# Optimization experiments

Hardware: AMD Instinct MI355X
Metric: run time of the kernel (lower is better)

The kernel has to match this reference:

```python
"""Two consecutive layers of a chunk-causal hybrid streaming encoder, evaluated for two request groups that share the same parameters.

Layer i uses token mixer (i mod 2): layer 0 = DSA-style sparse attention (a lightweight token indexer picks the top-k admissible keys per query, which are gathered and attended with softmax plus a shared T5 relative-position bias); layer 1 = stick-breaking attention (sigmoid breaks, log-space cumulative sums, strictly causal, no positional encoding). Every layer: x <- LN(alpha*x + mixer(x)); x <- LN(alpha*x + sqrelu_mlp(x)); x <- x + sigmoid(x Wg) * (p[i] Wp).

Inputs:
  x_prompt (BATCH, SEQ, D_MODEL), x_sample (DEC_BATCH, DEC_SEQ, D_MODEL)
  cache_k_a, cache_v_a (N_LAYERS_A, DEC_BATCH, PAST_LEN, N_KV_A, HEAD_DIM)
  cache_kidx_a (N_LAYERS_A, DEC_BATCH, PAST_LEN, IDX_DIM)
  cache_k_b, cache_v_b (N_LAYERS_B, DEC_BATCH, PAST_LEN, N_HEADS_B, HEAD_DIM)
  p_prompt (DEPTH, BATCH, SEQ, PLE_DIM), p_sample (DEPTH, DEC_BATCH, DEC_SEQ, PLE_DIM)
  weights (see setup_inputs)

Output tuple:
  y_prompt (BATCH, SEQ, D_MODEL), y_sample (DEC_BATCH, DEC_SEQ, D_MODEL),
  new_k_a_prompt, new_v_a_prompt (N_LAYERS_A, BATCH, SEQ, N_KV_A, HEAD_DIM),
  new_kidx_a_prompt (N_LAYERS_A, BATCH, SEQ, IDX_DIM),
  new_k_b_prompt, new_v_b_prompt (N_LAYERS_B, BATCH, SEQ, N_HEADS_B, HEAD_DIM),
  new_k_a_sample, new_v_a_sample (N_LAYERS_A, DEC_BATCH, DEC_SEQ, N_KV_A, HEAD_DIM),
  new_kidx_a_sample (N_LAYERS_A, DEC_BATCH, DEC_SEQ, IDX_DIM),
  new_k_b_sample, new_v_b_sample (N_LAYERS_B, DEC_BATCH, DEC_SEQ, N_HEADS_B, HEAD_DIM)
"""
import math
import jax
import jax.numpy as jnp
from jax import lax

D_MODEL = 2048
BATCH = 2
SEQ = 8192
DEPTH = 2
DEC_BATCH = 16
DEC_SEQ = 64
PAST_LEN = 4096

CHUNK = 64
Q_BLOCK = 128
N_MIXERS = 2
N_LAYERS_A = (DEPTH + N_MIXERS - 1) // N_MIXERS
N_LAYERS_B = DEPTH // N_MIXERS
HEAD_DIM = 128
N_HEADS_A = D_MODEL // HEAD_DIM
N_KV_A = 4
GROUP_A = N_HEADS_A // N_KV_A
N_IDX_HEADS = 16
IDX_DIM = 128
TOPK_MAX = 256
REL_BUCKETS = 32
REL_MAX_DIST = 128
N_HEADS_B = D_MODEL // HEAD_DIM
D_FF = 4 * D_MODEL
PLE_DIM = 256
LN_EPS = 1e-5
DEEPNORM_ALPHA = (2 * DEPTH) ** 0.25
DEEPNORM_BETA = (8 * DEPTH) ** -0.25
NEG_INF = -1e30
WIDTHS_A = (N_HEADS_A * HEAD_DIM, N_KV_A * HEAD_DIM, N_KV_A * HEAD_DIM,
            N_IDX_HEADS * IDX_DIM, IDX_DIM, N_IDX_HEADS)
SPLIT_A = [sum(WIDTHS_A[:i + 1]) for i in range(len(WIDTHS_A) - 1)]
D_IN_A = sum(WIDTHS_A)
D_IN_B = 3 * N_HEADS_B * HEAD_DIM


def layer_norm(x, g, b):
    xf = x.astype(jnp.float32)
    mu = jnp.mean(xf, axis=-1, keepdims=True)
    var = jnp.mean(jnp.square(xf - mu), axis=-1, keepdims=True)
    y = (xf - mu) * lax.rsqrt(var + LN_EPS)
    return (y * g.astype(jnp.float32) + b.astype(jnp.float32)).astype(x.dtype)


def t5_bucket(rel):
    nb = REL_BUCKETS // 2
    n = -rel
    ret = jnp.where(n < 0, nb, 0)
    n = jnp.abs(n)
    max_exact = nb // 2
    nf = jnp.maximum(n, 1).astype(jnp.float32)
    large = max_exact + (jnp.log(nf / max_exact) / math.log(REL_MAX_DIST / max_exact)
                         * (nb - max_exact)).astype(jnp.int32)
    large = jnp.minimum(large, nb - 1)
    return ret + jnp.where(n < max_exact, n, large)


def dsa_project(x, w_in):
    B, T, _ = x.shape
    q, k, v, qi, ki, wi = jnp.split(x @ w_in, SPLIT_A, axis=-1)
    q = q.reshape(B, T, N_KV_A, GROUP_A, HEAD_DIM)
    k = k.reshape(B, T, N_KV_A, HEAD_DIM)
    v = v.reshape(B, T, N_KV_A, HEAD_DIM)
    qi = qi.reshape(B, T, N_IDX_HEADS, IDX_DIM)
    return q, k, v, qi, ki, wi


def dsa_attend(q, qi, wi, q_pos, k_all, v_all, ki_all, topk, rel_bias):
    B, Tq = q.shape[0], q.shape[1]
    S = k_all.shape[1]
    rel = jax.nn.relu(jnp.einsum('bthd,bsd->bths', qi, ki_all).astype(jnp.float32) * IDX_DIM ** -0.5)
    w = wi.astype(jnp.float32) * N_IDX_HEADS ** -0.5
    score = jnp.einsum('bth,bths->bts', w, rel)
    k_pos = jnp.arange(S, dtype=jnp.int32)
    admissible = (k_pos[None, :] // CHUNK) <= (q_pos[:, None] // CHUNK)
    score = jnp.where(admissible[None], score, NEG_INF)
    _, idx = lax.top_k(score, topk)
    valid = (idx // CHUNK) <= (q_pos[None, :, None] // CHUNK)
    bidx = jnp.arange(B)[:, None, None]
    k_sel = k_all[bidx, idx]
    v_sel = v_all[bidx, idx]
    logits = jnp.einsum('btkgd,btskd->btkgs', q, k_sel).astype(jnp.float32) * HEAD_DIM ** -0.5
    bias = rel_bias[t5_bucket(idx - q_pos[None, :, None])].astype(jnp.float32)
    bias = bias.reshape(B, Tq, topk, N_KV_A, GROUP_A).transpose(0, 1, 3, 4, 2)
    logits = jnp.where(valid[:, :, None, None, :], logits + bias, NEG_INF)
    p = jax.nn.softmax(logits, axis=-1).astype(v_all.dtype)
    o = jnp.einsum('btkgs,btskd->btkgd', p, v_sel)
    return o.reshape(B, Tq, N_HEADS_A * HEAD_DIM)


def to_blocks(a):
    B, T = a.shape[0], a.shape[1]
    return a.reshape((B, T // Q_BLOCK, Q_BLOCK) + a.shape[2:]).swapaxes(0, 1)


def from_blocks(o):
    nblk, B = o.shape[0], o.shape[1]
    return o.swapaxes(0, 1).reshape((B, nblk * Q_BLOCK) + o.shape[3:])


def mixer_a_prompt(x, w_in, w_out, rel_bias):
    B, T, _ = x.shape
    q, k, v, qi, ki, wi = dsa_project(x, w_in)
    topk = min(TOPK_MAX, T // 4)
    starts = jnp.arange(T // Q_BLOCK, dtype=jnp.int32) * Q_BLOCK

    def one_block(args):
        qb, qib, wib, start = args
        q_pos = start + jnp.arange(Q_BLOCK, dtype=jnp.int32)
        return dsa_attend(qb, qib, wib, q_pos, k, v, ki, topk, rel_bias)

    o = from_blocks(lax.map(one_block, (to_blocks(q), to_blocks(qi), to_blocks(wi), starts)))
    return o @ w_out, k, v, ki


def mixer_a_sample(x, cache_k, cache_v, cache_ki, w_in, w_out, rel_bias):
    B, n, _ = x.shape
    P = cache_k.shape[1]
    q, k, v, qi, ki, wi = dsa_project(x, w_in)
    k_all = jnp.concatenate([cache_k, k], axis=1)
    v_all = jnp.concatenate([cache_v, v], axis=1)
    ki_all = jnp.concatenate([cache_ki, ki], axis=1)
    topk = min(TOPK_MAX, (P + n) // 4)
    q_pos = P + jnp.arange(n, dtype=jnp.int32)
    o = dsa_attend(q, qi, wi, q_pos, k_all, v_all, ki_all, topk, rel_bias)
    return o @ w_out, k, v, ki


def sb_project(x, w_in):
    B, T, _ = x.shape
    q, k, v = jnp.split(x @ w_in, 3, axis=-1)
    shp = (B, T, N_HEADS_B, HEAD_DIM)
    return q.reshape(shp), k.reshape(shp), v.reshape(shp)


def sb_attend(q, k_all, v_all, q_pos):
    B, Tq = q.shape[0], q.shape[1]
    S = k_all.shape[1]
    z = jnp.einsum('bthd,bshd->bhts', q, k_all).astype(jnp.float32) * HEAD_DIM ** -0.5
    k_pos = jnp.arange(S, dtype=jnp.int32)
    m = k_pos[None, :] < q_pos[:, None]
    log_1m = jnp.where(m, jax.nn.log_sigmoid(-z), 0.0)
    later = lax.cumsum(log_1m, axis=3, reverse=True) - log_1m
    a = jnp.where(m, jnp.exp(jax.nn.log_sigmoid(z) + later), 0.0).astype(v_all.dtype)
    o = jnp.einsum('bhts,bshd->bthd', a, v_all)
    return o.reshape(B, Tq, N_HEADS_B * HEAD_DIM)


def mixer_b_prompt(x, w_in, w_out):
    B, T, _ = x.shape
    q, k, v = sb_project(x, w_in)
    starts = jnp.arange(T // Q_BLOCK, dtype=jnp.int32) * Q_BLOCK

    def one_block(args):
        qb, start = args
        q_pos = start + jnp.arange(Q_BLOCK, dtype=jnp.int32)
        return sb_attend(qb, k, v, q_pos)

    o = from_blocks(lax.map(one_block, (to_blocks(q), starts)))
    return o @ w_out, k, v


def mixer_b_sample(x, cache_k, cache_v, w_in, w_out):
    B, n, _ = x.shape
    P = cache_k.shape[1]
    q, k, v = sb_project(x, w_in)
    k_all = jnp.concatenate([cache_k, k], axis=1)
    v_all = jnp.concatenate([cache_v, v], axis=1)
    q_pos = P + jnp.arange(n, dtype=jnp.int32)
    o = sb_attend(q, k_all, v_all, q_pos)
    return o @ w_out, k, v


def finish_layer(x, mix, p_i, ln1g, ln1b, ln2g, ln2b, wu, wd, wp, wg):
    x = layer_norm(DEEPNORM_ALPHA * x + mix, ln1g, ln1b)
    h = jnp.square(jax.nn.relu(x @ wu)) @ wd
    x = layer_norm(DEEPNORM_ALPHA * x + h, ln2g, ln2b)
    return x + jax.nn.sigmoid(x @ wg) * (p_i @ wp)


def setup_inputs(seed: int = 0) -> dict:
    key = jax.random.key(seed)
    ks = jax.random.split(key, 22)

    def nrm(k, shape, scale=1.0):
        return jax.random.normal(k, shape, jnp.float32) * scale

    hd_a = N_HEADS_A * HEAD_DIM
    hd_b = N_HEADS_B * HEAD_DIM
    return {
        'x_prompt': nrm(ks[0], (BATCH, SEQ, D_MODEL)),
        'x_sample': nrm(ks[1], (DEC_BATCH, DEC_SEQ, D_MODEL)),
        'cache_k_a': nrm(ks[2], (N_LAYERS_A, DEC_BATCH, PAST_LEN, N_KV_A, HEAD_DIM)),
        'cache_v_a': nrm(ks[3], (N_LAYERS_A, DEC_BATCH, PAST_LEN, N_KV_A, HEAD_DIM)),
        'cache_kidx_a': nrm(ks[4], (N_LAYERS_A, DEC_BATCH, PAST_LEN, IDX_DIM)),
        'cache_k_b': nrm(ks[5], (N_LAYERS_B, DEC_BATCH, PAST_LEN, N_HEADS_B, HEAD_DIM)),
        'cache_v_b': nrm(ks[6], (N_LAYERS_B, DEC_BATCH, PAST_LEN, N_HEADS_B, HEAD_DIM)),
        'p_prompt': nrm(ks[7], (DEPTH, BATCH, SEQ, PLE_DIM)),
        'p_sample': nrm(ks[8], (DEPTH, DEC_BATCH, DEC_SEQ, PLE_DIM)),
        'rel_bias': nrm(ks[9], (REL_BUCKETS, N_HEADS_A), 0.5),
        'w_in_a': nrm(ks[10], (N_LAYERS_A, D_MODEL, D_IN_A), D_MODEL ** -0.5),
        'w_out_a': nrm(ks[11], (N_LAYERS_A, hd_a, D_MODEL), DEEPNORM_BETA * hd_a ** -0.5),
        'w_in_b': nrm(ks[12], (N_LAYERS_B, D_MODEL, D_IN_B), D_MODEL ** -0.5),
        'w_out_b': nrm(ks[13], (N_LAYERS_B, hd_b, D_MODEL), DEEPNORM_BETA * hd_b ** -0.5),
        'ln1_g': 1.0 + nrm(ks[14], (DEPTH, D_MODEL), 0.01),
        'ln1_b': nrm(ks[15], (DEPTH, D_MODEL), 0.01),
        'ln2_g': 1.0 + nrm(ks[16], (DEPTH, D_MODEL), 0.01),
        'ln2_b': nrm(ks[17], (DEPTH, D_MODEL), 0.01),
        'w_up': nrm(ks[18], (DEPTH, D_MODEL, D_FF), D_MODEL ** -0.5),
        'w_down': nrm(ks[19], (DEPTH, D_FF, D_MODEL), DEEPNORM_BETA * D_FF ** -0.5),
        'w_ple': nrm(ks[20], (DEPTH, PLE_DIM, D_MODEL), PLE_DIM ** -0.5),
        'w_ple_gate': nrm(ks[21], (DEPTH, D_MODEL, D_MODEL), D_MODEL ** -0.5),
    }


def reference(x_prompt, x_sample, cache_k_a, cache_v_a, cache_kidx_a, cache_k_b, cache_v_b,
              p_prompt, p_sample, rel_bias, w_in_a, w_out_a, w_in_b, w_out_b,
              ln1_g, ln1_b, ln2_g, ln2_b, w_up, w_down, w_ple, w_ple_gate):
    xp, xs = x_prompt, x_sample
    ka_p, va_p, kia_p, kb_p, vb_p = [], [], [], [], []
    ka_s, va_s, kia_s, kb_s, vb_s = [], [], [], [], []
    for i in range(DEPTH):
        j = i // N_MIXERS
        if i % N_MIXERS == 0:
            mix_p, k_new, v_new, ki_new = mixer_a_prompt(xp, w_in_a[j], w_out_a[j], rel_bias)
            ka_p.append(k_new)
            va_p.append(v_new)
            kia_p.append(ki_new)
            mix_s, k_new, v_new, ki_new = mixer_a_sample(xs, cache_k_a[j], cache_v_a[j], cache_kidx_a[j],
                                                         w_in_a[j], w_out_a[j], rel_bias)
            ka_s.append(k_new)
            va_s.append(v_new)
            kia_s.append(ki_new)
        else:
            mix_p, k_new, v_new = mixer_b_prompt(xp, w_in_b[j], w_out_b[j])
            kb_p.append(k_new)
            vb_p.append(v_new)
            mix_s, k_new, v_new = mixer_b_sample(xs, cache_k_b[j], cache_v_b[j], w_in_b[j], w_out_b[j])
            kb_s.append(k_new)
            vb_s.append(v_new)
        xp = finish_layer(xp, mix_p, p_prompt[i], ln1_g[i], ln1_b[i], ln2_g[i], ln2_b[i],
                          w_up[i], w_down[i], w_ple[i], w_ple_gate[i])
        xs = finish_layer(xs, mix_s, p_sample[i], ln1_g[i], ln1_b[i], ln2_g[i], ln2_b[i],
                          w_up[i], w_down[i], w_ple[i], w_ple_gate[i])
    return (xp, xs,
            jnp.stack(ka_p), jnp.stack(va_p), jnp.stack(kia_p), jnp.stack(kb_p), jnp.stack(vb_p),
            jnp.stack(ka_s), jnp.stack(va_s), jnp.stack(kia_s), jnp.stack(kb_s), jnp.stack(vb_s))
```

## Files before the change

### kernel.hip

```cpp
#include <hip/hip_runtime.h>
#include <cstdio>
#include <cstdint>
#ifndef MK_PER_PHASE
#define MK_PER_PHASE 0
#endif
#ifndef MK_PH_MASK
#define MK_PH_MASK 0xffffffffu
#endif
constexpr int NWAVES = 8, NTHREADS = 512;
constexpr int DM = 2048, SEQ = 8192, MP = 16384, DECB = 16, DECS = 64, MS = 1024, MT = 17408, PAST = 4096, SALL = 4160;
constexpr int NINA = 5264, NINA_PAD = 5376, NINB = 6144, DFF = 8192, PLE = 256, HD = 128, KVW = 512, TOPK = 256;
constexpr float LN_EPS = 1e-5f, ALPHA = 1.41421356237309515f;
constexpr float QK_SCALE = 0.08838834764831845f;
constexpr float WI_SCALE = 0.25f * 0.08838834764831845f;
constexpr int NPH = 19;

constexpr size_t O_Y = 0;
constexpr size_t O_KAP = (size_t)MT * DM, O_VAP = O_KAP + (size_t)MP * KVW, O_KIP = O_VAP + (size_t)MP * KVW;
constexpr size_t O_KBP = O_KIP + (size_t)MP * HD, O_VBP = O_KBP + (size_t)MP * DM;
constexpr size_t O_KAS = O_VBP + (size_t)MP * DM, O_VAS = O_KAS + (size_t)MS * KVW, O_KIS = O_VAS + (size_t)MS * KVW;
constexpr size_t O_KBS = O_KIS + (size_t)MS * HD, O_VBS = O_KBS + (size_t)MS * DM, O_END = O_VBS + (size_t)MS * DM;
static_assert(O_END == 127008768, "d_out layout");

constexpr size_t MiB = 1u << 20;
constexpr size_t WS_CTL = 0, CTL_ZERO_BYTES = 1 * MiB;
constexpr size_t WS_WINA = 2 * MiB, WS_WOUTA = 23 * MiB, WS_WINB = 31 * MiB, WS_WOUTB = 55 * MiB, WS_WUP = 63 * MiB, WS_WDOWN = 127 * MiB, WS_WG = 191 * MiB, WS_WP = 207 * MiB;
constexpr size_t WS_PB = 210 * MiB, WS_XB = 228 * MiB, WS_X1B = 296 * MiB, WS_X2B = 364 * MiB, WS_QB = 432 * MiB, WS_OB = 500 * MiB, WS_QIB = 568 * MiB;
constexpr size_t WS_KAP = 636 * MiB, WS_VAP = 652 * MiB, WS_KAS = 668 * MiB, WS_VAS = 733 * MiB, WS_KIP = 798 * MiB, WS_KIS = 802 * MiB, WS_WI = 819 * MiB;
constexpr size_t WS_IDX = 821 * MiB, WS_CNT = 838 * MiB, WS_RES = 840 * MiB, WS_Y0 = 976 * MiB, WS_PW = 1112 * MiB, WS_H = 1248 * MiB;
constexpr size_t WS_SCP = 1248 * MiB  , WS_SCS = 1760 * MiB, WS_PART = 1778 * MiB  , WS_END = 1842 * MiB;
static_assert(WS_WINA + (size_t)NINA_PAD * DM * 2 <= WS_WOUTA && WS_PB + (size_t)2 * MT * PLE * 2 <= WS_XB && WS_XB + (size_t)MT * DM * 2 <= WS_X1B && WS_KAS + (size_t)DECB * SALL * KVW * 2 <= WS_VAS
              && WS_KIS + (size_t)DECB * SALL * HD * 2 <= WS_WI && WS_WI + (size_t)MT * 16 * 4 <= WS_IDX && WS_IDX + (size_t)MT * TOPK * 4 <= WS_CNT && WS_RES + (size_t)MT * DM * 4 <= WS_Y0
              && WS_H + (size_t)MT * DFF * 2 <= WS_SCS && WS_SCP + (size_t)MP * SEQ * 4 <= WS_SCS && WS_SCS + (size_t)MS * SALL * 4 <= WS_PART && WS_PART + (size_t)8 * MS * DM * 4 <= WS_END, "d_ws map");
constexpr size_t WS_KBB = WS_QIB, WS_VBB = WS_KAP;
static_assert(WS_VBB + (size_t)MT * DM * 2 <= WS_KIP, "VBB overlay");
constexpr size_t D_VBB = (WS_VBB - WS_KBB) / 2;
constexpr size_t D_VAP = (WS_VAP - WS_KAP) / 2, D_KAS = (WS_KAS - WS_KAP) / 2, D_VAS = (WS_VAS - WS_KAP) / 2, D_KIS = (WS_KIS - WS_KIP) / 2;
constexpr int CW_BAR = 4096;
constexpr int CW_QSB = 8448;
constexpr int CW_QSC = 8192;

constexpr int RING_BYTES = 135168;
constexpr int LDSCTL_OFF = RING_BYTES, MISC_OFF = LDSCTL_OFF + 320;
constexpr int LDS_BYTES = 147456;
static_assert(MISC_OFF + 128 <= LDS_BYTES, "LDS map");

#define GAS __attribute__((address_space(1)))
#define LAS __attribute__((address_space(3)))
typedef unsigned short bf16;
typedef unsigned v4u __attribute__((ext_vector_type(4)));
typedef unsigned v2u __attribute__((ext_vector_type(2)));
typedef float f32x4 __attribute__((ext_vector_type(4)));
typedef float f32x2 __attribute__((ext_vector_type(2)));
typedef float f32x16 __attribute__((ext_vector_type(16)));
typedef short bf16x8 __attribute__((ext_vector_type(8)));
typedef __bf16 bf16x2_t __attribute__((ext_vector_type(2)));
#define LDS_WAIT() asm volatile("s_waitcnt lgkmcnt(0)" ::: "memory")
#define VM_WAIT() asm volatile("s_waitcnt vmcnt(0)" ::: "memory")
__device__ __forceinline__ unsigned pk2(float lo, float hi) { f32x2 v = {lo, hi}; bf16x2_t b = __builtin_convertvector(v, bf16x2_t); return __builtin_bit_cast(unsigned, b); }
__device__ __forceinline__ float bf_lo(unsigned w) { return __uint_as_float(w << 16); }
__device__ __forceinline__ float bf_hi(unsigned w) { return __uint_as_float(w & 0xffff0000u); }
__device__ __forceinline__ float dot2bf(unsigned a, unsigned b, float c) { return __builtin_amdgcn_fdot2_f32_bf16(__builtin_bit_cast(bf16x2_t, a), __builtin_bit_cast(bf16x2_t, b), c, false); }
namespace pg8 {
#define PG8_LAS __attribute__((address_space(3)))
typedef unsigned short bf16_t;
typedef short bf16x8 __attribute__((ext_vector_type(8)));
typedef float f32x4 __attribute__((ext_vector_type(4)));
typedef unsigned u32x4 __attribute__((ext_vector_type(4)));
constexpr int BM = 256, BK = 64, HALF = 128, HTB = HALF * BK * 2  , STAGE_BYTES = 8 * HTB, NXCD = 8, WGM = 8;

__host__ __device__ __forceinline__ int lds_byte(int r, int c) { const int st = (r >> 4) * 2 + (c >> 5), rr = r & 15, cc = c & 31, ob = rr * 64 + cc * 2; return st * 1024 + (ob ^ (((ob >> 9) & 1) << 5)); }
__host__ __device__ __forceinline__ void stage_rc(int b, int& R, int& C) { const int st = b / 1024, sb = b % 1024, swz = sb ^ (((sb >> 9) & 1) << 5); R = (st >> 1) * 16 + swz / 64; C = (st & 1) * 32 + (swz % 64) / 2; }
__host__ __device__ __forceinline__ int perm32(int rho) { const int n = rho >> 4, i = rho & 15; return 8 * (i >> 2) + 4 * n + (i & 3); }

struct Unit { int pm, pn, ks; };
struct Gemm { const bf16_t* A; const bf16_t* Bt; int M, N, K, ld; };

struct StaticOrder {
    int nM, nN, nwg, G, c;
    __host__ __device__ void init(int M, int N, int G_, int c_) { nM = M / BM; nN = N / BM; nwg = nM * nN; G = G_; c = c_; }
    __host__ __device__ bool next(int i, Unit& u) const {
        const long L = (long)i * G + c; if (L >= nwg) return false;
        int wgid = (int)L; { const int q = nwg / NXCD, r = nwg % NXCD, xcd = wgid % NXCD, off = wgid / NXCD; wgid = (xcd < r ? xcd * (q + 1) : r * (q + 1) + (xcd - r) * q) + off; }
        const int nig = WGM * nN, gid = wgid / nig, fm = gid * WGM, gsz = (nM - fm) < WGM ? (nM - fm) : WGM;
        u.pm = fm + ((wgid % nig) % gsz); u.pn = (wgid % nig) / gsz; u.ks = 0; return true;
    }
    __device__ __forceinline__ void a_ready(const Unit&) const {}
    __device__ __forceinline__ void done(const Unit&) const {}
};

__device__ __forceinline__ unsigned cvt_pk_bf16(float lo, float hi) { unsigned r; asm volatile("v_cvt_pk_bf16_f32 %0, %1, %2" : "=v"(r) : "v"(lo), "v"(hi)); return r; }
typedef float f32x2 __attribute__((ext_vector_type(2)));
__device__ __forceinline__ void st_bf16x8(bf16_t* p, const f32x4& a, const f32x4& b) { u32x4 w; w.x = ::pk2(a[0], a[1]); w.y = ::pk2(a[2], a[3]); w.z = ::pk2(b[0], b[1]); w.w = ::pk2(b[2], b[3]); *(u32x4*)p = w; }
__device__ __forceinline__ void st_f32x8(float* p, const f32x4& a, const f32x4& b) { *(f32x4*)p = a; *(f32x4*)(p + 4) = b; }
#define PG8_EPI_LOOP(...) \
    _Pragma("unroll") for (int ai = 0; ai < 2; ++ai) _Pragma("unroll") for (int m = 0; m < 4; ++m) { const int row = u.pm * BM + ai * HALF + wr * 64 + m * 16 + fr; \
        _Pragma("unroll") for (int bj = 0; bj < 2; ++bj) { const int cl = bj * HALF + wc * 32 + 8 * fq; const f32x4 v0 = acc[ai][bj][m][0], v1 = acc[ai][bj][m][1]; __VA_ARGS__ } }
#define PG8_EPI_LOOP_F(...) \
    _Pragma("unroll") for (int ai = 0; ai < 2; ++ai) _Pragma("unroll") for (int m = 0; m < 4; ++m) { const int row = u.pm * BM + ai * HALF + wr * 64 + m * 16 + fr; \
        _Pragma("unroll") for (int bj = 0; bj < 2; ++bj) { const int cl = bj * HALF + wc * 32 + 8 * fq; const f32x4 v0 = acc[ai][bj][m][0], v1 = acc[ai][bj][m][1]; __VA_ARGS__ } asm volatile("" ::: "memory"); }

struct EpiInA {
    static constexpr bool PERM = true, AFTER_DRAIN = false;
    bf16_t *Q, *QI, *KAP, *KIP; float* WI; float* out;
    __device__ __forceinline__ void operator()(const f32x4 (&acc)[2][2][4][2], const Unit& u, int wr, int wc, int fr, int fq) const {
        const int pn = u.pn; const bool samp = u.pm >= 64;
        float* fb = nullptr; bf16_t* bb; int ld; bool remap = false;
        if (pn < 8) { bb = Q + pn * BM; ld = ::DM; }
        else if (pn < 12) { const bool isv = pn >= 10; const int c0 = (pn & 1) * BM; ld = ::KVW; remap = samp;
            fb = out + (samp ? (isv ? ::O_VAS : ::O_KAS) - (size_t)::MP * ::KVW : (isv ? ::O_VAP : ::O_KAP)) + c0;
            bb = KAP + (samp ? (isv ? ::D_VAS : ::D_KAS) : (isv ? ::D_VAP : (size_t)0)) + c0; }
        else if (pn < 20) { bb = QI + (pn - 12) * BM; ld = ::DM; }
        else { ld = ::HD; remap = samp; fb = out + (samp ? ::O_KIS - (size_t)::MP * ::HD : ::O_KIP); bb = KIP + (samp ? ::D_KIS : (size_t)0); }
        PG8_EPI_LOOP(
            const int rs = row - ::MP; const size_t brow = remap ? ((size_t)(rs >> 6) * ::SALL + ::PAST + (rs & 63)) : (size_t)row;
            if (pn == 20 && cl >= 128) { if (cl < 144) st_f32x8(WI + (size_t)row * 16 + (cl - 128), v0 * ::WI_SCALE, v1 * ::WI_SCALE); }
            else { if (fb) st_f32x8(fb + (size_t)row * ld + cl, v0, v1); st_bf16x8(bb + brow * ld + cl, v0, v1); }
        )
    }
};
struct EpiInB {
    static constexpr bool PERM = true, AFTER_DRAIN = false;
    bf16_t* Q; bf16_t* KBB; float* out;
    __device__ __forceinline__ void operator()(const f32x4 (&acc)[2][2][4][2], const Unit& u, int wr, int wc, int fr, int fq) const {
        const int pn = u.pn; const bool samp = u.pm >= 64; const bool isv = pn >= 16;
        float* fb = nullptr; bf16_t* bb;
        if (pn < 8) bb = Q + pn * BM;
        else { const int c0 = (pn & 7) * BM; bb = KBB + (isv ? ::D_VBB : (size_t)0) + c0; fb = out + (samp ? (isv ? ::O_VBS : ::O_KBS) - (size_t)::MP * ::DM : (isv ? ::O_VBP : ::O_KBP)) + c0; }
        PG8_EPI_LOOP(
            if (fb) st_f32x8(fb + (size_t)row * ::DM + cl, v0, v1);
            st_bf16x8(bb + (size_t)row * ::DM + cl, v0, v1);
        )
    }
};
struct EpiResid {
    static constexpr bool PERM = true, AFTER_DRAIN = false;
    const float* x; float* RES;
    __device__ __forceinline__ void operator()(const f32x4 (&acc)[2][2][4][2], const Unit& u, int wr, int wc, int fr, int fq) const {
        const int pn = u.pn;
        PG8_EPI_LOOP_F(
            const size_t off = (size_t)row * ::DM + pn * BM + cl; const f32x4 x0 = *(const f32x4*)(x + off), x1 = *(const f32x4*)(x + off + 4);
            st_f32x8(RES + off, x0 * ::ALPHA + v0, x1 * ::ALPHA + v1);
        )
    }
};
struct EpiPart {
    static constexpr bool PERM = true, AFTER_DRAIN = false;
    float* PART;
    __device__ __forceinline__ void operator()(const f32x4 (&acc)[2][2][4][2], const Unit& u, int wr, int wc, int fr, int fq) const {
        const int pn = u.pn; float* base = PART + (size_t)u.ks * ::MS * ::DM;
        PG8_EPI_LOOP( st_f32x8(base + (size_t)(row - ::MP) * ::DM + pn * BM + cl, v0, v1); )
    }
};
struct SplitOrder {
    int G, c;
    __device__ __forceinline__ bool next(int i, Unit& u) const { const int L = i * G + c; if (L >= 256) return false; u.pm = 64 + (L & 3); u.pn = (L >> 2) & 7; u.ks = L >> 5; return true; }
    __device__ __forceinline__ void a_ready(const Unit&) const {}
    __device__ __forceinline__ void done(const Unit&) const {}
};
struct EpiSqRelu {
    static constexpr bool PERM = true, AFTER_DRAIN = false;
    bf16_t* H;
    __device__ __forceinline__ void operator()(const f32x4 (&acc)[2][2][4][2], const Unit& u, int wr, int wc, int fr, int fq) const {
        const int pn = u.pn;
        PG8_EPI_LOOP(
            f32x4 a = __builtin_elementwise_max(v0, (f32x4){0.f, 0.f, 0.f, 0.f}), b = __builtin_elementwise_max(v1, (f32x4){0.f, 0.f, 0.f, 0.f});
            st_bf16x8(H + (size_t)row * ::DFF + pn * BM + cl, a * a, b * b);
        )
    }
};
struct EpiStoreF32 {
    static constexpr bool PERM = true, AFTER_DRAIN = false;
    float* C;
    __device__ __forceinline__ void operator()(const f32x4 (&acc)[2][2][4][2], const Unit& u, int wr, int wc, int fr, int fq) const {
        const int pn = u.pn;
        PG8_EPI_LOOP( st_f32x8(C + (size_t)row * ::DM + pn * BM + cl, v0, v1); )
    }
};
struct EpiGate {
    static constexpr bool PERM = true, AFTER_DRAIN = false;
    const float* X2; const float* PW; float* Y; bf16_t* YB;
    __device__ __forceinline__ f32x4 sig(const f32x4& v) const { f32x4 r;
#pragma unroll
        for (int i = 0; i < 4; ++i) r[i] = __builtin_amdgcn_rcpf(1.0f + __expf(-v[i])); return r; }
    __device__ __forceinline__ void operator()(const f32x4 (&acc)[2][2][4][2], const Unit& u, int wr, int wc, int fr, int fq) const {
        const int pn = u.pn;
        PG8_EPI_LOOP_F(
            const size_t off = (size_t)row * ::DM + pn * BM + cl;
            const f32x4 y0 = *(const f32x4*)(X2 + off) + sig(v0) * *(const f32x4*)(PW + off), y1 = *(const f32x4*)(X2 + off + 4) + sig(v1) * *(const f32x4*)(PW + off + 4);
            st_f32x8(Y + off, y0, y1); if (YB) st_bf16x8(YB + off, y0, y1);
        )
    }
};
template <class Epi, class Sched, bool ALIGN_EPI = false, bool SP2 = false>
__device__ __forceinline__ void gemm_phase(PG8_LAS unsigned char* lds, const Gemm g, const Sched& S, const Epi& E) {
    const int tid = threadIdx.x, wid = __builtin_amdgcn_readfirstlane(tid >> 6), lane = tid & 63, wr = wid >> 2, wc = wid & 3, fr = lane & 15, fq = lane >> 4;
    const int K = g.ld, nt = g.K / BK;
    const size_t kslice = (size_t)g.K * 2;
    unsigned voffA[2], voffB[2];
#pragma unroll
    for (int i = 0; i < 2; ++i) { int R, C; stage_rc(tid * 16 + i * 8192, R, C); const int Rb = Epi::PERM ? ((R & ~31) + perm32(R & 31)) : R;
        voffA[i] = (unsigned)(R * K + C) * 2u; voffB[i] = (unsigned)(Rb * K + C) * 2u; }
    const size_t kstep = (size_t)(BK * 2);
    const size_t hstep = (size_t)HALF * K * 2;
    const size_t tstep = 2 * hstep;
    const unsigned ldsw = (unsigned)wid * 1024u;
    const int aoff = lds_byte(wr * 64 + fr, fq * 8), boff = lds_byte(wc * 32 + fr, fq * 8);
#define PG8_SA(b, h) (((b) * 2 + (h)) * HTB)
#define PG8_SB(b, h) ((4 + (b) * 2 + (h)) * HTB)
#define PG8_STAGE(bufoff, gbase, voff) do { _Pragma("unroll") for (int _i = 0; _i < 2; ++_i) \
        __builtin_amdgcn_global_load_lds((const unsigned*)((const char*)(gbase) + (voff)[_i]), (PG8_LAS unsigned*)(lds + (bufoff) + ldsw + _i * 8192), 16, 0, 0); } while (0)
#define PG8_LDA(dst, b, h) do { _Pragma("unroll") for (int m = 0; m < 4; ++m) _Pragma("unroll") for (int k = 0; k < 2; ++k) dst[m][k] = *(const PG8_LAS bf16x8*)(lds + PG8_SA(b, h) + aoff + m * 2048 + k * 1024); } while (0)
#define PG8_LDB(dst, b, h) do { _Pragma("unroll") for (int n = 0; n < 2; ++n) _Pragma("unroll") for (int k = 0; k < 2; ++k) dst[n][k] = *(const PG8_LAS bf16x8*)(lds + PG8_SB(b, h) + boff + n * 2048 + k * 1024); } while (0)
#define PG8_MMA(ai, bj, At, Bt) do { __builtin_amdgcn_s_setprio(1); _Pragma("unroll") for (int m = 0; m < 4; ++m) _Pragma("unroll") for (int n = 0; n < 2; ++n) _Pragma("unroll") for (int k = 0; k < 2; ++k) \
        acc[ai][bj][m][n] = __builtin_amdgcn_mfma_f32_16x16x32_bf16(Bt[n][k], At[m][k], acc[ai][bj][m][n], 0, 0, 0); __builtin_amdgcn_s_setprio(0); } while (0)
#define PG8_WAIT_V(n) asm volatile("s_waitcnt vmcnt(" #n ")" ::: "memory")
#define PG8_WAIT_L(n) asm volatile("s_waitcnt lgkmcnt(" #n ")" ::: "memory")
#define PG8_BAR __builtin_amdgcn_s_barrier()
#define PG8_SCHED __builtin_amdgcn_sched_barrier(0)
    Unit cur, nxt; int ui = 0;
    if (!S.next(0, cur)) return;
    f32x4 acc[2][2][4][2];
#pragma unroll
    for (int a = 0; a < 2; ++a)
#pragma unroll
        for (int b = 0; b < 2; ++b)
#pragma unroll
            for (int m = 0; m < 4; ++m)
#pragma unroll
                for (int n = 0; n < 2; ++n) acc[a][b][m][n] = (f32x4){0.f, 0.f, 0.f, 0.f};
    bf16x8 At[4][2], B0[2][2], B1[2][2];
    const char* cA = (const char*)g.A + (size_t)cur.pm * tstep + cur.ks * kslice; const char* cB = (const char*)g.Bt + (size_t)cur.pn * tstep + cur.ks * kslice;
    S.a_ready(cur);
    if constexpr (SP2) {
        PG8_STAGE(PG8_SB(0, 0), cB, voffB); PG8_STAGE(PG8_SB(0, 1), cB + hstep, voffB); PG8_STAGE(PG8_SA(0, 0), cA, voffA); PG8_STAGE(PG8_SA(0, 1), cA + hstep, voffA);
        if (wr == 1) PG8_BAR;
        PG8_WAIT_V(2); PG8_BAR;
        PG8_STAGE(PG8_SB(1, 0), cB + kstep, voffB); PG8_STAGE(PG8_SA(1, 0), cA + kstep, voffA); PG8_STAGE(PG8_SB(1, 1), cB + hstep + kstep, voffB);
        PG8_WAIT_V(6); PG8_BAR;
    } else {
        PG8_STAGE(PG8_SB(0, 0), cB, voffB); PG8_STAGE(PG8_SA(0, 0), cA, voffA); PG8_STAGE(PG8_SB(0, 1), cB + hstep, voffB); PG8_STAGE(PG8_SA(0, 1), cA + hstep, voffA);
        if (wr == 1) PG8_BAR;
        PG8_WAIT_V(4); PG8_BAR;
        PG8_STAGE(PG8_SB(1, 0), cB + kstep, voffB); PG8_STAGE(PG8_SA(1, 0), cA + kstep, voffA); PG8_STAGE(PG8_SB(1, 1), cB + hstep + kstep, voffB);
        PG8_WAIT_V(6); PG8_BAR;
    }
    for (;;) {
        const bool has_next = S.next(ui + 1, nxt);
        const char* nA = has_next ? (const char*)g.A + (size_t)nxt.pm * tstep + nxt.ks * kslice : cA; const char* nB = has_next ? (const char*)g.Bt + (size_t)nxt.pn * tstep + nxt.ks * kslice : cB;
        for (int t = 0; t < nt; t += 2) {
            const bool last = (t == nt - 2);
            const char* a1 = cA + (size_t)(t + 1) * kstep;
            const char* a2 = last ? nA : cA + (size_t)(t + 2) * kstep; const char* b2 = last ? nB : cB + (size_t)(t + 2) * kstep;
            const char* a3 = a2 + kstep; const char* b3 = b2 + kstep;
            if (last && has_next) S.a_ready(nxt);
            if constexpr (SP2) {
            PG8_LDB(B0, 0, 0); PG8_LDB(B1, 0, 1); PG8_SCHED; PG8_LDA(At, 0, 0); PG8_STAGE(PG8_SA(1, 1), a1 + hstep, voffA);
            PG8_WAIT_V(8); PG8_WAIT_L(0); PG8_BAR; PG8_MMA(0, 0, At, B0); PG8_MMA(0, 1, At, B1); PG8_BAR; PG8_SCHED;
            PG8_LDA(At, 0, 1); PG8_STAGE(PG8_SB(0, 0), b2, voffB); PG8_STAGE(PG8_SB(0, 1), b2 + hstep, voffB); PG8_STAGE(PG8_SA(0, 0), a2, voffA);
            PG8_WAIT_V(8); PG8_WAIT_L(0); PG8_BAR; PG8_MMA(1, 0, At, B0); PG8_MMA(1, 1, At, B1); PG8_BAR; PG8_SCHED;
            PG8_LDB(B0, 1, 0); PG8_LDB(B1, 1, 1); PG8_SCHED; PG8_LDA(At, 1, 0); PG8_STAGE(PG8_SA(0, 1), a2 + hstep, voffA);
            PG8_WAIT_V(8); PG8_WAIT_L(0); PG8_BAR; PG8_MMA(0, 0, At, B0); PG8_MMA(0, 1, At, B1); PG8_BAR; PG8_SCHED;
            PG8_LDA(At, 1, 1); PG8_STAGE(PG8_SB(1, 0), b3, voffB); PG8_STAGE(PG8_SB(1, 1), b3 + hstep, voffB); PG8_STAGE(PG8_SA(1, 0), a3, voffA);
            PG8_WAIT_V(8); PG8_WAIT_L(0); PG8_BAR; PG8_MMA(1, 0, At, B0); PG8_MMA(1, 1, At, B1); PG8_BAR; PG8_SCHED;
            } else {
            PG8_LDB(B0, 0, 0); PG8_SCHED; PG8_LDA(At, 0, 0); PG8_STAGE(PG8_SA(1, 1), a1 + hstep, voffA);
            PG8_WAIT_L(8); PG8_BAR; PG8_WAIT_L(0); PG8_MMA(0, 0, At, B0); PG8_BAR; PG8_SCHED;
            PG8_LDB(B1, 0, 1); PG8_STAGE(PG8_SB(0, 0), b2, voffB);
            PG8_BAR; PG8_WAIT_L(0); PG8_MMA(0, 1, At, B1); PG8_BAR;
            PG8_LDA(At, 0, 1); PG8_STAGE(PG8_SA(0, 0), a2, voffA);
            PG8_BAR; PG8_WAIT_L(0); PG8_MMA(1, 0, At, B0); PG8_BAR; PG8_SCHED;
            PG8_STAGE(PG8_SB(0, 1), b2 + hstep, voffB);
            PG8_WAIT_V(6); PG8_BAR; PG8_MMA(1, 1, At, B1); PG8_BAR;
            PG8_LDB(B0, 1, 0); PG8_SCHED; PG8_LDA(At, 1, 0); PG8_STAGE(PG8_SA(0, 1), a2 + hstep, voffA);
            PG8_WAIT_L(8); PG8_BAR; PG8_WAIT_L(0); PG8_MMA(0, 0, At, B0); PG8_BAR; PG8_SCHED;
            PG8_LDB(B1, 1, 1); PG8_STAGE(PG8_SB(1, 0), b3, voffB);
            PG8_BAR; PG8_WAIT_L(0); PG8_MMA(0, 1, At, B1); PG8_BAR;
            PG8_LDA(At, 1, 1); PG8_STAGE(PG8_SA(1, 0), a3, voffA);
            PG8_BAR; PG8_WAIT_L(0); PG8_MMA(1, 0, At, B0); PG8_BAR; PG8_SCHED;
            PG8_STAGE(PG8_SB(1, 1), b3 + hstep, voffB);
            PG8_WAIT_V(6); PG8_BAR; PG8_MMA(1, 1, At, B1); PG8_BAR;
            }
        }
        if constexpr (ALIGN_EPI) { if (wr == 0) PG8_BAR; }
        if constexpr (!Epi::AFTER_DRAIN) { E(acc, cur, wr, wc, fr, fq); S.done(cur); }
        if (!has_next) break;
#pragma unroll
        for (int a = 0; a < 2; ++a)
#pragma unroll
            for (int b = 0; b < 2; ++b)
#pragma unroll
                for (int m = 0; m < 4; ++m)
#pragma unroll
                    for (int n = 0; n < 2; ++n) acc[a][b][m][n] = (f32x4){0.f, 0.f, 0.f, 0.f};
        cur = nxt; cA = nA; cB = nB; ++ui;
        if constexpr (ALIGN_EPI) { if (wr == 1) PG8_BAR; }
    }
    PG8_WAIT_V(0);
    if constexpr (!ALIGN_EPI) { if (wr == 0) PG8_BAR; }
    PG8_BAR;
    if constexpr (Epi::AFTER_DRAIN) { E.fused(acc, cur, wr, wc, fr, fq, lds, wid, lane); S.done(cur); }
#undef PG8_SA
#undef PG8_SB
#undef PG8_STAGE
#undef PG8_LDA
#undef PG8_LDB
#undef PG8_MMA
#undef PG8_WAIT_V
#undef PG8_WAIT_L
#undef PG8_BAR
#undef PG8_SCHED
}
}
#define XB_TMO      128
#define XB_XCNT(j)  (256  + 64 * (j))
#define XB_XSUB(j)  (1280 + 64 * (j))
#define XB_XGEN(j)  (2304 + 64 * (j))
#define XB_TOP      3328
#define XB_TOPGEN   3392
#define XCD_BAR_WORDS 3456
#define XB_SPIN_CAP (1u << 18)

__device__ __forceinline__ unsigned xb_ld(unsigned* p)              { return __hip_atomic_load(p, __ATOMIC_RELAXED, __HIP_MEMORY_SCOPE_AGENT); }
__device__ __forceinline__ unsigned xb_add(unsigned* p, unsigned v) { return __hip_atomic_fetch_add(p, v, __ATOMIC_RELAXED, __HIP_MEMORY_SCOPE_AGENT); }
__device__ __forceinline__ unsigned xb_xcc_id() { return (unsigned)__builtin_amdgcn_s_getreg((3 << 11) | 20) & 0xFu; }
#define XB_SPIN(cond, bar) do { unsigned _sp = 0; while (cond) { __builtin_amdgcn_s_sleep(1); \
    if ((++_sp & 255u) == 0u) { if (xb_ld(&(bar)[XB_TMO])) break; if (_sp > XB_SPIN_CAP) { atomicAdd(&(bar)[XB_TMO], 1u); break; } } } } while (0)

struct XcdBarrier {
    unsigned* bar; unsigned x;
    volatile LAS unsigned* st;
};

__device__ __forceinline__ XcdBarrier xcd_barrier_post(unsigned* bar, volatile LAS unsigned* st) {
    XcdBarrier b; b.bar = bar; b.x = xb_xcc_id(); b.st = st;
    if (threadIdx.x == 0) (void)xb_add(&bar[XB_XCNT(b.x)], 1u);
    return b;
}
__device__ __forceinline__ void xcd_barrier_complete(unsigned* bar, unsigned x, unsigned& nloc, unsigned& nx) {
    const unsigned G = gridDim.x * gridDim.y * gridDim.z;
    unsigned sum, cnt, mine, sp = 0u;
    for (;;) {
        sum = 0u; cnt = 0u; mine = 0u;
#pragma unroll
        for (unsigned j = 0; j < 16; ++j) { const unsigned c = xb_ld(&bar[XB_XCNT(j)]); sum += c; cnt += (c > 0u) ? 1u : 0u; mine = (j == x) ? c : mine; }
        if (sum == G) break;
        __builtin_amdgcn_s_sleep(1);
        if ((++sp & 255u) == 0u) { if (xb_ld(&bar[XB_TMO])) break; if (sp > XB_SPIN_CAP) { atomicAdd(&bar[XB_TMO], 1u); break; } }
    }
    nloc = mine > 0u ? mine : 1u; nx = cnt > 0u ? cnt : 1u;
}

__device__ __forceinline__ void xcd_barrier(const XcdBarrier& b) {
    asm volatile("s_waitcnt vmcnt(0)" ::: "memory");
    __syncthreads();
    if (threadIdx.x == 0) {
        unsigned* bar = b.bar;
        __builtin_amdgcn_s_waitcnt(0);
        unsigned nloc = b.st[0], nx = b.st[1];
        if (nloc == 0u) { xcd_barrier_complete(bar, b.x, nloc, nx); b.st[0] = nloc; b.st[1] = nx; }
        const unsigned old = xb_add(&bar[XB_XSUB(b.x)], 1u);
        const unsigned gen = old / nloc;
        if (old + 1u == (gen + 1u) * nloc) {
            __builtin_amdgcn_fence(__ATOMIC_RELEASE, "agent");
            asm volatile("s_waitcnt vmcnt(0)" ::: "memory");
            const unsigned og = xb_add(&bar[XB_TOP], 1u);
            const unsigned tg = og / nx;
            if (og + 1u == (tg + 1u) * nx) xb_add(&bar[XB_TOPGEN], 1u);
            else XB_SPIN(xb_ld(&bar[XB_TOPGEN]) == tg, bar);
            __builtin_amdgcn_fence(__ATOMIC_ACQUIRE, "agent");
            xb_add(&bar[XB_XGEN(b.x)], 1u);
            asm volatile("s_waitcnt vmcnt(0)" ::: "memory");
        } else {
            XB_SPIN(xb_ld(&bar[XB_XGEN(b.x)]) == gen, bar);
            __builtin_amdgcn_fence(__ATOMIC_ACQUIRE, "agent");
            asm volatile("s_waitcnt vmcnt(0)" ::: "memory");
        }
    }
    __syncthreads();
}
#ifndef MK_PROBE
#define MK_PROBE 0
#endif
#define NREP(bit) (((MK_PROBE >> (bit)) & 1) ? 2 : 1)
#define GEMM2X(call) do { call; if (NREP(0) > 1) { call; } } while (0)
#define NREP2(b1, b2) ((((MK_PROBE >> (b1)) | (MK_PROBE >> (b2))) & 1) ? 2 : 1)
#ifndef MK_GATE_PART
#define MK_GATE_PART 3
#endif
typedef GAS unsigned gu32;
#define RLX_AGENT __ATOMIC_RELAXED, __HIP_MEMORY_SCOPE_AGENT
#define MFMA32(a, b, c) __builtin_amdgcn_mfma_f32_32x32x16_bf16((a), (b), (c), 0, 0, 0)

struct Ctx { LAS unsigned char* lds; volatile LAS unsigned* MISC; int tid, lane, wave, G, bx, gw, NGW; };
__device__ __forceinline__ int crow(int r, int hi) { return (r & 3) + 8 * (r >> 2) + 4 * hi; }

constexpr int TR_PITCH = 132;
__device__ __forceinline__ void p0_transpose_item(const float* W, int K, int N, int NP, bf16* WT, LAS unsigned char* scr, int item, int lane) {
    const int nblk = NP / 64, kb = item / nblk, nb = item % nblk, k0 = 64 * kb, n0 = 64 * nb;
    const int kp = lane >> 4, n4 = lane & 15; const bool inn = n0 + 4 * n4 < N;
    f32x4 va[8], vb[8];
    const float* src = W + (size_t)(k0 + 2 * kp) * N + n0 + 4 * n4;
#pragma unroll
    for (int i = 0; i < 8; ++i) { va[i] = inn ? *(const f32x4*)(src + (size_t)(8 * i) * N) : (f32x4){0.f, 0.f, 0.f, 0.f}; vb[i] = inn ? *(const f32x4*)(src + (size_t)(8 * i + 1) * N) : (f32x4){0.f, 0.f, 0.f, 0.f}; }
#pragma unroll
    for (int i = 0; i < 8; ++i)
#pragma unroll
        for (int e = 0; e < 4; ++e) *(LAS unsigned*)(scr + (4 * n4 + e) * TR_PITCH + (8 * i + 2 * kp) * 2) = pk2(va[i][e], vb[i][e]);
    LDS_WAIT();
    const int nr = lane >> 3, c = lane & 7;
#pragma unroll
    for (int j = 0; j < 8; ++j) { const int n = 8 * j + nr; const LAS unsigned* s = (const LAS unsigned*)(scr + n * TR_PITCH + 16 * c);
        v4u o; o.x = s[0]; o.y = s[1]; o.z = s[2]; o.w = s[3];
        *(v4u*)(WT + (size_t)(n0 + n) * K + k0 + 8 * c) = o; }
    LDS_WAIT();
}
__device__ __forceinline__ void transpose_job(const Ctx& C, const float* W, int K, int N, int NP, bf16* WT) {
    LAS unsigned char* scr = C.lds + C.wave * 16384;
    const int nitems = (K / 64) * (NP / 64);
    for (int it = C.gw; it < nitems; it += C.NGW) p0_transpose_item(W, K, N, NP, WT, scr, it, C.lane);
}
__device__ __forceinline__ void cvt_job(const Ctx& C, const float* src, bf16* dst, int nseg, int seglen, size_t sstride, size_t dstride) {
    const int vps = seglen / 8; const long total = (long)nseg * vps; const long NGT = (long)C.G * NTHREADS;
    for (long i0 = (long)C.bx * NTHREADS + C.tid; i0 < total; i0 += 4 * NGT) {
        f32x4 a[4], b[4]; size_t doff[4]; bool ok[4];
#pragma unroll
        for (int u = 0; u < 4; ++u) { const long i = i0 + u * NGT; ok[u] = i < total; const long ii = ok[u] ? i : i0; const int seg = (int)(ii / vps), off = (int)(ii % vps) * 8;
            a[u] = *(const f32x4*)(src + seg * sstride + off); b[u] = *(const f32x4*)(src + seg * sstride + off + 4); doff[u] = seg * dstride + off; }
#pragma unroll
        for (int u = 0; u < 4; ++u) if (ok[u]) { v4u o; o.x = pk2(a[u].x, a[u].y); o.y = pk2(a[u].z, a[u].w); o.z = pk2(b[u].x, b[u].y); o.w = pk2(b[u].z, b[u].w); *(v4u*)(dst + doff[u]) = o; }
    }
}

__device__ __forceinline__ float wave_sum(float v) {
#pragma unroll
    for (int o = 1; o < 64; o <<= 1) v += __shfl_xor(v, o);
    return v;
}
__device__ __forceinline__ void ln_phase(const Ctx& C, float* RES, bf16* XO, const float* g, const float* b, const float* xs, const float* PART) {
    for (int row = C.gw; row < MT; row += C.NGW) {
        f32x4* xr = (f32x4*)(RES + (size_t)row * DM) + C.lane;
        f32x4 v[8]; float s = 0.f;
        if (row < MP) {
#pragma unroll
            for (int j = 0; j < 8; ++j) v[j] = xr[64 * j];
        } else {
            const f32x4* xp = (const f32x4*)(xs + (size_t)row * DM) + C.lane;
#pragma unroll
            for (int j = 0; j < 8; ++j) v[j] = xp[64 * j] * ALPHA;
#pragma unroll 2
            for (int ks = 0; ks < 8; ++ks) { const f32x4* pp = (const f32x4*)(PART + ((size_t)ks * MS + (row - MP)) * DM) + C.lane;
#pragma unroll
                for (int j = 0; j < 8; ++j) v[j] += pp[64 * j]; }
        }
#pragma unroll
        for (int j = 0; j < 8; ++j) s += (v[j].x + v[j].y) + (v[j].z + v[j].w);
        const float mean = wave_sum(s) * (1.f / DM); float s2 = 0.f;
#pragma unroll
        for (int j = 0; j < 8; ++j) { v[j] = v[j] - mean; s2 += (v[j].x * v[j].x + v[j].y * v[j].y) + (v[j].z * v[j].z + v[j].w * v[j].w); }
        const float rstd = 1.f / sqrtf(wave_sum(s2) * (1.f / DM) + LN_EPS);
        v2u* o8 = (v2u*)(XO + (size_t)row * DM) + C.lane;
#pragma unroll
        for (int j = 0; j < 8; ++j) { const f32x4 gg = ((const f32x4*)g)[C.lane + 64 * j], bb = ((const f32x4*)b)[C.lane + 64 * j]; const f32x4 y = v[j] * rstd * gg + bb;
            xr[64 * j] = y; v2u w; w.x = pk2(y.x, y.y); w.y = pk2(y.z, y.w); o8[64 * j] = w; }
    }
}

constexpr int SC_QPITCH = 4112, SC_NITEMS = 160 + 2304;
__device__ __forceinline__ void scores_phase(const Ctx& C, unsigned* qhead, const bf16* QIB, const bf16* KIP, const bf16* KIS, const float* WI, float* SCP, float* SCS) {
    const int q = C.lane & 31, hh = C.lane >> 5;
    for (;;) {
        if (C.tid == 0) C.MISC[0] = __hip_atomic_fetch_add(qhead, 1u, RLX_AGENT);
        __syncthreads();
        int id = (int)C.MISC[0];
        __syncthreads();
        if (id >= SC_NITEMS) break;
        int row0, nk, ch, stride; const bf16* KI; float* SC;
        if (id < 160) { const int qt = id / 5; ch = id % 5; const int rs0 = qt * 32, b = rs0 >> 6; row0 = MP + rs0; KI = KIS + (size_t)b * SALL * HD; nk = SALL; SC = SCS + (size_t)rs0 * SALL; stride = SALL; }
        else { id -= 160; int k = 7; while (id >= 64 * (k + 1)) { id -= 64 * (k + 1); --k; }
            const int per = 4 * (k + 1), ci = id / per, rem = id % per, c = 16 * k + 15 - ci, tile4 = rem / (k + 1); ch = rem % (k + 1);
            const int b = tile4 >> 1, t0 = c * 64 + (tile4 & 1) * 32; row0 = b * SEQ + t0; KI = KIP + (size_t)b * SEQ * HD; nk = 64 * (c + 1); SC = SCP + (size_t)row0 * SEQ; stride = SEQ; }
        const int s_begin = ch * 1024, nkc = (nk - s_begin) < 1024 ? (nk - s_begin) : 1024, ntiles = nkc >> 5;
#pragma unroll 4
        for (int i = 0; i < 16; ++i) { const int p = C.tid + NTHREADS * i, qq = p >> 8, off = (p & 255) * 16;
            const v4u v = *(const v4u*)((const char*)QIB + (size_t)(row0 + qq) * (DM * 2) + off); *(LAS v4u*)(C.lds + qq * SC_QPITCH + off) = v; }
        LAS float* wl = (LAS float*)(C.lds + 32 * SC_QPITCH);
        { const int qq = C.tid >> 4, h2 = C.tid & 15; wl[qq * 17 + h2] = WI[(size_t)(row0 + qq) * 16 + h2]; }
        __syncthreads();
        const LAS unsigned char* qb = C.lds + q * SC_QPITCH + hh * 16;
        for (int ti = C.wave; ti < ntiles; ti += NWAVES) {
            const int s0 = s_begin + ti * 32;
            const bf16* kp = KI + (size_t)(s0 + q) * HD + 8 * hh;
            bf16x8 kf[8];
#pragma unroll
            for (int kk = 0; kk < 8; ++kk) kf[kk] = *(const bf16x8*)(kp + 16 * kk);
            f32x16 acc;
#pragma unroll
            for (int r = 0; r < 16; ++r) acc[r] = 0.f;
#pragma unroll 2
            for (int h = 0; h < 16; ++h) {
                f32x16 c; const float wh = wl[q * 17 + h];
#pragma unroll
                for (int r = 0; r < 16; ++r) c[r] = 0.f;
#pragma unroll
                for (int kk = 0; kk < 8; ++kk) { const bf16x8 bq = *(const LAS bf16x8*)(qb + h * 256 + kk * 32); c = MFMA32(kf[kk], bq, c); }
#pragma unroll
                for (int r = 0; r < 16; ++r) acc[r] += wh * __builtin_fmaxf(c[r], 0.f);
            }
            float* sp = SC + (size_t)q * stride + s0 + 4 * hh;
#pragma unroll
            for (int g = 0; g < 4; ++g) *(f32x4*)(sp + 8 * g) = (f32x4){acc[4 * g], acc[4 * g + 1], acc[4 * g + 2], acc[4 * g + 3]};
        }
        __syncthreads();
    }
}

__device__ __forceinline__ unsigned tokey(float f) { const unsigned u = __float_as_uint(f); return (u & 0x80000000u) ? ~u : (u | 0x80000000u); }
__device__ __forceinline__ void select_phase(const Ctx& C, const float* SCP, const float* SCS, int* IDX, int* CNT) {
    LAS unsigned* hist = (LAS unsigned*)(C.lds + C.wave * 1024);
    const int lane = C.lane; const unsigned long long ltm = (1ull << lane) - 1ull;
    for (int row = C.gw; row < MT; row += C.NGW) {
        int n; const float* sc;
        if (row < MP) { const int t = row & (SEQ - 1); n = 64 * ((t >> 6) + 1); sc = SCP + (size_t)row * SEQ; } else { n = SALL; sc = SCS + (size_t)(row - MP) * SALL; }
        int* ip = IDX + (size_t)row * TOPK;
        if (n <= TOPK) {
#pragma unroll
            for (int k = 0; k < 4; ++k) { const int i = lane + 64 * k; ip[i] = (i < n) ? i : 0; }
            if (lane == 0) CNT[row] = n;
            continue;
        }
        v4u kreg[32];
#pragma unroll
        for (int it = 0; it < 32; ++it) { kreg[it] = (v4u){0u, 0u, 0u, 0u};
            if ((it >> 2) * 1024 < n) { if (it * 256 + lane * 4 < n) { const f32x4 v = *(const f32x4*)(sc + it * 256 + lane * 4); kreg[it] = (v4u){tokey(v.x), tokey(v.y), tokey(v.z), tokey(v.w)}; } } }
        unsigned prefix = 0u, mask = 0u, krem = TOPK;
        for (int pass = 0; pass < 4; ++pass) {
            const int shift = 24 - 8 * pass;
            *(LAS v4u*)(hist + 4 * lane) = (v4u){0u, 0u, 0u, 0u};
            LDS_WAIT();
#pragma unroll
            for (int it = 0; it < 32; ++it) if ((it >> 2) * 1024 < n) {
#pragma unroll
                for (int e = 0; e < 4; ++e) { const unsigned key = kreg[it][e]; if ((key & mask) == prefix) __hip_atomic_fetch_add(hist + ((key >> shift) & 255u), 1u, __ATOMIC_RELAXED, __HIP_MEMORY_SCOPE_WORKGROUP); } }
            LDS_WAIT();
            const v4u hc = *(const LAS v4u*)(hist + 4 * lane);
            const unsigned tot = hc.x + hc.y + hc.z + hc.w; unsigned x = tot;
#pragma unroll
            for (int o = 1; o < 64; o <<= 1) { const unsigned y = __shfl_down(x, o); if (lane + o < 64) x += y; }
            const unsigned a3 = x - tot, a2 = a3 + hc.w, a1 = a2 + hc.z, a0 = a1 + hc.y;
            int fe = -1; unsigned fa = 0u;
            if (a3 < krem && krem <= a3 + hc.w) { fe = 3; fa = a3; } else if (a2 < krem && krem <= a2 + hc.z) { fe = 2; fa = a2; }
            else if (a1 < krem && krem <= a1 + hc.y) { fe = 1; fa = a1; } else if (a0 < krem && krem <= a0 + hc.x) { fe = 0; fa = a0; }
            const unsigned long long bal = __ballot(fe >= 0); const int src = bal ? (__ffsll((long long)bal) - 1) : 0;
            const unsigned d = (unsigned)__shfl(4 * lane + fe, src), above = (unsigned)__shfl((int)fa, src);
            krem -= above; prefix |= d << shift; mask |= 0xffu << shift;
        }
        int outc = 0, eqs = 0;
#pragma unroll
        for (int it = 0; it < 32; ++it) if ((it >> 2) * 1024 < n) {
            bool eq[4], sel[4];
#pragma unroll
            for (int e = 0; e < 4; ++e) { eq[e] = kreg[it][e] == prefix; sel[e] = kreg[it][e] > prefix; }
            const unsigned long long anyeq = __ballot(eq[0] || eq[1] || eq[2] || eq[3]);
            if (anyeq) {
                const int mine = (int)eq[0] + (int)eq[1] + (int)eq[2] + (int)eq[3];
                int below = 0, total = 0;
#pragma unroll
                for (int e = 0; e < 4; ++e) { const unsigned long long bb = __ballot(eq[e]); below += __popcll(bb & ltm); total += __popcll(bb); }
                int r = eqs + below;
#pragma unroll
                for (int e = 0; e < 4; ++e) { if (eq[e]) { if ((unsigned)r < krem) sel[e] = true; ++r; } }
                eqs += total; (void)mine;
            }
#pragma unroll
            for (int e = 0; e < 4; ++e) { const unsigned long long sb = __ballot(sel[e]); const int pos = outc + __popcll(sb & ltm); if (sel[e] && pos < TOPK) ip[pos] = it * 256 + lane * 4 + e; outc += __popcll(sb); }
        }
        if (lane == 0) CNT[row] = outc < TOPK ? outc : TOPK;
    }
}

__device__ __forceinline__ int t5_bucket(int n  ) {
    const int ret = (n < 0) ? 16 : 0; n = n < 0 ? -n : n;
    if (n < 8) return ret + n;
    const int lg = 31 - __builtin_clz((unsigned)(n * n));
    const int large = 2 + lg; return ret + (large < 15 ? large : 15);
}
__device__ __forceinline__ float dpp_quad_sum(float t) {
    t += __builtin_bit_cast(float, __builtin_amdgcn_mov_dpp(__builtin_bit_cast(int, t), 0xB1, 0xF, 0xF, true));
    t += __builtin_bit_cast(float, __builtin_amdgcn_mov_dpp(__builtin_bit_cast(int, t), 0x4E, 0xF, 0xF, true));
    return t;
}
__device__ __forceinline__ void sattn_task(int row, int g, int qpos, const bf16* Kb, const bf16* Vb, int cnt, const int* ip, const bf16* QB, bf16* OB,
                                           LAS int* idxl, LAS float* lg, const LAS float* biasl, int lane) {
#pragma unroll
    for (int k = 0; k < 4; ++k) { const int j = lane + 64 * k; const int v = ip[j]; idxl[j] = (j < cnt) ? v : 0; }
    const int kq = lane >> 2, c4 = lane & 3;
    unsigned qreg[4][16];
    { const bf16* qp = QB + (size_t)row * DM + (4 * g) * HD + 32 * c4;
#pragma unroll
      for (int hq = 0; hq < 4; ++hq)
#pragma unroll
          for (int i = 0; i < 4; ++i) { const v4u a = *(const v4u*)(qp + hq * HD + 8 * i); qreg[hq][4 * i] = a.x; qreg[hq][4 * i + 1] = a.y; qreg[hq][4 * i + 2] = a.z; qreg[hq][4 * i + 3] = a.w; } }
    LDS_WAIT();
#define SA_QK_LOAD(KD, B) do { _Pragma("unroll") for (int rr = 0; rr < 4; ++rr) { const int key = idxl[16 * (4 * (B) + rr) + kq]; const bf16* kp = Kb + (size_t)key * KVW + 32 * c4; \
        _Pragma("unroll") for (int i = 0; i < 4; ++i) KD[rr][i] = *(const v4u*)(kp + 8 * i); } } while (0)
#define SA_QK_COMP(KD, B) do { _Pragma("unroll") for (int rr = 0; rr < 4; ++rr) { float s[4]; \
        _Pragma("unroll") for (int hq = 0; hq < 4; ++hq) { float t = 0.f; \
            _Pragma("unroll") for (int i = 0; i < 4; ++i) { t = dot2bf(KD[rr][i].x, qreg[hq][4 * i], t); t = dot2bf(KD[rr][i].y, qreg[hq][4 * i + 1], t); t = dot2bf(KD[rr][i].z, qreg[hq][4 * i + 2], t); t = dot2bf(KD[rr][i].w, qreg[hq][4 * i + 3], t); } \
            s[hq] = dpp_quad_sum(t); } \
        const float sv = c4 == 0 ? s[0] : c4 == 1 ? s[1] : c4 == 2 ? s[2] : s[3]; \
        lg[(16 * (4 * (B) + rr) + kq) * 4 + c4] = sv; } } while (0)
    { v4u kdA[4][4], kdB[4][4];
      SA_QK_LOAD(kdA, 0); SA_QK_LOAD(kdB, 1); SA_QK_COMP(kdA, 0); SA_QK_LOAD(kdA, 2); SA_QK_COMP(kdB, 1); SA_QK_LOAD(kdB, 3); SA_QK_COMP(kdA, 2); SA_QK_COMP(kdB, 3); }
#undef SA_QK_LOAD
#undef SA_QK_COMP
    LDS_WAIT();
    float l[4][4];
#pragma unroll
    for (int k = 0; k < 4; ++k) { const int j = lane + 64 * k; const f32x4 l4 = *(const LAS f32x4*)(lg + 4 * j); const int key = idxl[j]; const int bk = t5_bucket(qpos - key);
        const f32x4 b4 = *(const LAS f32x4*)(biasl + bk * 16 + 4 * g); const bool valid = j < cnt;
#pragma unroll
        for (int hq = 0; hq < 4; ++hq) l[k][hq] = valid ? l4[hq] * QK_SCALE + b4[hq] : -INFINITY; }
    LDS_WAIT();
#pragma unroll
    for (int hq = 0; hq < 4; ++hq) { float m = __builtin_fmaxf(__builtin_fmaxf(l[0][hq], l[1][hq]), __builtin_fmaxf(l[2][hq], l[3][hq]));
#pragma unroll
        for (int o = 1; o < 64; o <<= 1) m = __builtin_fmaxf(m, __shfl_xor(m, o));
        float sum = 0.f;
#pragma unroll
        for (int k = 0; k < 4; ++k) { l[k][hq] = __expf(l[k][hq] - m); sum += l[k][hq]; }
        sum = wave_sum(sum); const float inv = 1.0f / sum;
#pragma unroll
        for (int k = 0; k < 4; ++k) l[k][hq] *= inv; }
#pragma unroll
    for (int k = 0; k < 4; ++k) { const int j = lane + 64 * k; *(LAS f32x4*)(lg + 4 * j) = (f32x4){l[k][0], l[k][1], l[k][2], l[k][3]}; }
    LDS_WAIT();
    const int ks = lane >> 4, dc = lane & 15;
    f32x2 o[4][4];
#pragma unroll
    for (int hq = 0; hq < 4; ++hq)
#pragma unroll
        for (int i = 0; i < 4; ++i) o[hq][i] = (f32x2){0.f, 0.f};
    const bf16* vp = Vb + 8 * dc;
#define SA_PV_LOAD(W, B) do { _Pragma("unroll") for (int u = 0; u < 16; ++u) { const int key = idxl[64 * (B) + 4 * u + ks]; W[u] = *(const v4u*)(vp + (size_t)key * KVW); } } while (0)
#define SA_PV_COMP(W, B) do { _Pragma("unroll") for (int u = 0; u < 16; ++u) { const f32x4 p4 = *(const LAS f32x4*)(lg + 4 * (64 * (B) + 4 * u + ks)); \
        const f32x2 v0 = (f32x2){bf_lo(W[u].x), bf_hi(W[u].x)}, v1 = (f32x2){bf_lo(W[u].y), bf_hi(W[u].y)}, v2 = (f32x2){bf_lo(W[u].z), bf_hi(W[u].z)}, v3 = (f32x2){bf_lo(W[u].w), bf_hi(W[u].w)}; \
        _Pragma("unroll") for (int hq = 0; hq < 4; ++hq) { const float ph = p4[hq]; o[hq][0] += ph * v0; o[hq][1] += ph * v1; o[hq][2] += ph * v2; o[hq][3] += ph * v3; } } } while (0)
    { v4u wA[16], wB[16];
      SA_PV_LOAD(wA, 0); SA_PV_LOAD(wB, 1); SA_PV_COMP(wA, 0); SA_PV_LOAD(wA, 2); SA_PV_COMP(wB, 1); SA_PV_LOAD(wB, 3); SA_PV_COMP(wA, 2); SA_PV_COMP(wB, 3); }
#undef SA_PV_LOAD
#undef SA_PV_COMP
    v4u st = (v4u){0u, 0u, 0u, 0u};
#pragma unroll
    for (int hq = 0; hq < 4; ++hq) { unsigned pk[4];
#pragma unroll
        for (int i = 0; i < 4; ++i) { float x = o[hq][i].x, y = o[hq][i].y; x += __shfl_xor(x, 16); x += __shfl_xor(x, 32); y += __shfl_xor(y, 16); y += __shfl_xor(y, 32); pk[i] = pk2(x, y); }
        if (ks == hq) st = (v4u){pk[0], pk[1], pk[2], pk[3]}; }
    *(v4u*)(OB + (size_t)row * DM + (4 * g + ks) * HD + 8 * dc) = st;
    LDS_WAIT();
}
__device__ __forceinline__ void sattn_phase(const Ctx& C, const float* rel_bias, const bf16* QB, const bf16* KAP, const bf16* VAP, const bf16* KAS, const bf16* VAS, const int* IDX, const int* CNT, bf16* OB) {
    LAS float* biasl = (LAS float*)C.lds;
    LAS int* idxl = (LAS int*)(C.lds + 2048 + C.wave * 5120); LAS float* lg = (LAS float*)(C.lds + 2048 + C.wave * 5120 + 1024);
    if (C.tid < 512) biasl[C.tid] = rel_bias[C.tid];
    __syncthreads();
    const int x8 = C.bx & 7, g = x8 & 3, par = x8 >> 2, wi = (C.bx >> 3) * NWAVES + C.wave, nw = (C.G >> 3) * NWAVES;
    for (int k = wi; k < SEQ + 512; k += nw) {
        if (k < SEQ) { const int row = par * SEQ + k;
            sattn_task(row, g, k, KAP + (size_t)par * SEQ * KVW + g * HD, VAP + (size_t)par * SEQ * KVW + g * HD, CNT[row], IDX + (size_t)row * TOPK, QB, OB, idxl, lg, biasl, C.lane); }
        else { const int j = k - SEQ, b = 2 * (j >> 6) + par, i = j & 63, row = MP + b * DECS + i;
            sattn_task(row, g, PAST + i, KAS + (size_t)b * SALL * KVW + g * HD, VAS + (size_t)b * SALL * KVW + g * HD, CNT[row], IDX + (size_t)row * TOPK, QB, OB, idxl, lg, biasl, C.lane); }
    }
}

constexpr int VT_PITCH = 320, SB_NTASK = 8192 + 512;
typedef short v4i16_t __attribute__((ext_vector_type(4)));
__device__ __forceinline__ bf16x8 pack8(const f32x4& a, const f32x4& b) { v4u w; w.x = pk2(a.x, a.y); w.y = pk2(a.z, a.w); w.z = pk2(b.x, b.y); w.w = pk2(b.z, b.w); return __builtin_bit_cast(bf16x8, w); }
__device__ __forceinline__ void sb_task(bool samp, int b, int h, int qpos0, int r0, const bf16* QB, const bf16* KBB, const bf16* VBB, const float* kcache, const float* vcache, bf16* OB, LAS unsigned char* vt, int lane) {
    const int q = lane & 31, hh = lane >> 5;
    bf16x8 qf[8];
    { const bf16* qp = QB + (size_t)(r0 + q) * DM + h * HD + 8 * hh;
#pragma unroll
      for (int kk = 0; kk < 8; ++kk) qf[kk] = *(const bf16x8*)(qp + 16 * kk); }
    f32x16 O[4];
#pragma unroll
    for (int db = 0; db < 4; ++db)
#pragma unroll
        for (int r = 0; r < 16; ++r) O[db][r] = 0.f;
    float R = 1.f; const int t = qpos0 + q;
    const int vkey = lane >> 1, vch0 = (lane & 1) * 8;
    const int rowbase = samp ? (MP + b * DECS - PAST) : b * SEQ;
    bf16x8 kf[8]; v4u vr[8]; bool have = false;
    for (int kt = qpos0 >> 5; kt >= 0; --kt) {
        const bool f32t = samp && (32 * kt < PAST);
        if (f32t) {
            const float* kl = kcache + ((size_t)(b * PAST + 32 * kt + q) * 16 + h) * HD + 8 * hh;
#pragma unroll
            for (int kk = 0; kk < 8; ++kk) { const f32x4 a = *(const f32x4*)(kl + 16 * kk), bq = *(const f32x4*)(kl + 16 * kk + 4); kf[kk] = pack8(a, bq); }
#pragma unroll
            for (int i = 0; i < 8; ++i) { const float* vl = vcache + ((size_t)(b * PAST + 32 * kt + vkey) * 16 + h) * HD + 8 * (vch0 + i); const f32x4 a = *(const f32x4*)vl, bq = *(const f32x4*)(vl + 4); vr[i] = __builtin_bit_cast(v4u, pack8(a, bq)); }
        } else if (!have) {
            const bf16* kl = KBB + (size_t)(rowbase + 32 * kt + q) * DM + h * HD + 8 * hh;
#pragma unroll
            for (int kk = 0; kk < 8; ++kk) kf[kk] = *(const bf16x8*)(kl + 16 * kk);
#pragma unroll
            for (int i = 0; i < 8; ++i) vr[i] = *(const v4u*)(VBB + (size_t)(rowbase + 32 * kt + vkey) * DM + h * HD + 8 * (vch0 + i));
        }
#pragma unroll
        for (int i = 0; i < 8; ++i) *(LAS v4u*)(vt + vkey * VT_PITCH + 16 * (vch0 + i)) = vr[i];
        f32x16 c;
#pragma unroll
        for (int r = 0; r < 16; ++r) c[r] = 0.f;
#pragma unroll
        for (int kk = 0; kk < 8; ++kk) c = MFMA32(kf[kk], qf[kk], c);
        have = false;
        if (kt > 0 && !(samp && (32 * (kt - 1) < PAST))) { have = true;
            const bf16* kl = KBB + (size_t)(rowbase + 32 * (kt - 1) + q) * DM + h * HD + 8 * hh;
#pragma unroll
            for (int kk = 0; kk < 8; ++kk) kf[kk] = *(const bf16x8*)(kl + 16 * kk);
#pragma unroll
            for (int i = 0; i < 8; ++i) vr[i] = *(const v4u*)(VBB + (size_t)(rowbase + 32 * (kt - 1) + vkey) * DM + h * HD + 8 * (vch0 + i));
        }
        float om[16], be[16];
#pragma unroll
        for (int r = 0; r < 16; ++r) { const int s = 32 * kt + crow(r, hh); const float z = c[r] * QK_SCALE; const float a = __expf(-__builtin_fabsf(z)); const float rr = __builtin_amdgcn_rcpf(1.0f + a), ar = a * rr;
            const bool m = s < t; const float beta = z > 0.f ? rr : ar, omb = z > 0.f ? ar : rr; om[r] = m ? omb : 1.f; be[r] = m ? beta : 0.f; }
        float pg[4], pp[4], tt[4];
#pragma unroll
        for (int gi = 0; gi < 4; ++gi) { pg[gi] = (om[4 * gi] * om[4 * gi + 1]) * (om[4 * gi + 2] * om[4 * gi + 3]); pp[gi] = __shfl_xor(pg[gi], 32); tt[gi] = pg[gi] * pp[gi]; }
        float SB[4]; SB[3] = 1.f; SB[2] = tt[3]; SB[1] = tt[3] * tt[2]; SB[0] = SB[1] * tt[1];
        float A[16];
#pragma unroll
        for (int gi = 0; gi < 4; ++gi) { const float s3 = R * SB[gi] * (hh == 0 ? pp[gi] : 1.f), s2 = s3 * om[4 * gi + 3], s1 = s2 * om[4 * gi + 2], s0 = s1 * om[4 * gi + 1];
            A[4 * gi + 3] = be[4 * gi + 3] * s3; A[4 * gi + 2] = be[4 * gi + 2] * s2; A[4 * gi + 1] = be[4 * gi + 1] * s1; A[4 * gi] = be[4 * gi] * s0; }
        R = R * (SB[0] * tt[0]);
        bf16x8 pf[2];
#pragma unroll
        for (int s = 0; s < 2; ++s) { v4u w; w.x = pk2(A[8 * s], A[8 * s + 1]); w.y = pk2(A[8 * s + 2], A[8 * s + 3]); w.z = pk2(A[8 * s + 4], A[8 * s + 5]); w.w = pk2(A[8 * s + 6], A[8 * s + 7]); pf[s] = __builtin_bit_cast(bf16x8, w); }
        { const int i16 = lane & 15, qq = i16 >> 2, pq = i16 & 3, blk = (lane >> 4) & 1;
          LAS unsigned char* vb0 = vt + (4 * hh + qq) * VT_PITCH + (16 * blk + 4 * pq) * 2;
#pragma unroll
          for (int db = 0; db < 4; ++db)
#pragma unroll
              for (int s = 0; s < 2; ++s) { LAS unsigned char* ap = vb0 + (16 * s) * VT_PITCH + 64 * db;
                  const v4i16_t lo = __builtin_amdgcn_ds_read_tr16_b64_v4i16((LAS v4i16_t*)ap), hi2 = __builtin_amdgcn_ds_read_tr16_b64_v4i16((LAS v4i16_t*)(ap + 8 * VT_PITCH));
                  const bf16x8 af = __builtin_shufflevector(lo, hi2, 0, 1, 2, 3, 4, 5, 6, 7); O[db] = MFMA32(af, pf[s], O[db]); } }
        LDS_WAIT();
        if (__all(R == 0.f)) break;
    }
#pragma unroll
    for (int db = 0; db < 4; ++db)
#pragma unroll
        for (int rg = 0; rg < 4; ++rg) { v2u w; w.x = pk2(O[db][4 * rg], O[db][4 * rg + 1]); w.y = pk2(O[db][4 * rg + 2], O[db][4 * rg + 3]);
            *(v2u*)(OB + (size_t)(r0 + q) * DM + h * HD + 32 * db + 8 * rg + 4 * hh) = w; }
}
__device__ __forceinline__ void sbattn_phase(const Ctx& C, unsigned* qhead, const bf16* QB, const bf16* KBB, const bf16* VBB, const float* kcache, const float* vcache, bf16* OB) {
    LAS unsigned char* vt = C.lds + C.wave * (32 * VT_PITCH);
    int id = 0; if (C.lane == 0) id = (int)__hip_atomic_fetch_add(qhead, 1u, RLX_AGENT); id = __builtin_amdgcn_readfirstlane(id);
    while (id < SB_NTASK) {
        int nid = 0; if (C.lane == 0) nid = (int)__hip_atomic_fetch_add(qhead, 1u, RLX_AGENT);
        if (id < 512) { const int b = id >> 5, h = (id >> 1) & 15, hf = id & 1; sb_task(true, b, h, PAST + 32 * hf, MP + b * DECS + 32 * hf, QB, KBB, VBB, kcache, vcache, OB, vt, C.lane); }
        else { const int j = id - 512, b = j >> 12, h = (j >> 8) & 15, qt = j & 255; sb_task(false, b, h, qt * 32, b * SEQ + qt * 32, QB, KBB, VBB, kcache, vcache, OB, vt, C.lane); }
        id = __builtin_amdgcn_readfirstlane(nid);
    }
}

struct Args { const float* in[22]; float* out; unsigned char* ws; int ph_lo, ph_hi; };
__global__ void __launch_bounds__(NTHREADS, 2) mk_fwd(Args args) {
    extern __shared__ __attribute__((aligned(16))) unsigned char lds_raw[];
    Ctx C;
    C.lds = (LAS unsigned char*)lds_raw; C.MISC = (volatile LAS unsigned*)(C.lds + MISC_OFF);
    C.tid = threadIdx.x; C.lane = C.tid & 63; C.wave = __builtin_amdgcn_readfirstlane(C.tid >> 6);
    C.G = gridDim.x; C.bx = blockIdx.x; C.gw = C.bx * NWAVES + C.wave; C.NGW = C.G * NWAVES;
    unsigned char* ws = args.ws; unsigned* ctl = (unsigned*)(ws + WS_CTL); float* out = args.out;
    for (int u = C.tid; u < (LDS_BYTES - LDSCTL_OFF) / 4; u += NTHREADS) ((LAS unsigned*)(C.lds + LDSCTL_OFF))[u] = 0u;
    __syncthreads();
    XcdBarrier bar; bar.bar = ctl + CW_BAR; bar.x = 0; bar.st = nullptr;
    if (!MK_PER_PHASE) bar = xcd_barrier_post(ctl + CW_BAR, C.MISC + 8);
    const int lo = args.ph_lo, hi = args.ph_hi;
#define IN(k) (lo <= (k) && (k) < hi)
#define PH_ON(k) ((MK_PH_MASK >> (k)) & 1u)
#define SEAM(k) do { if (!MK_PER_PHASE && IN(k) && IN((k) + 1)) xcd_barrier(bar); } while (0)
    const float *x_prompt = args.in[0], *x_sample = args.in[1], *cache_k_a = args.in[2], *cache_v_a = args.in[3], *cache_kidx_a = args.in[4], *cache_k_b = args.in[5], *cache_v_b = args.in[6];
    const float *p_prompt = args.in[7], *p_sample = args.in[8], *rel_bias = args.in[9], *w_in_a = args.in[10], *w_out_a = args.in[11], *w_in_b = args.in[12], *w_out_b = args.in[13];
    const float *ln1_g = args.in[14], *ln1_b = args.in[15], *ln2_g = args.in[16], *ln2_b = args.in[17], *w_up = args.in[18], *w_down = args.in[19], *w_ple = args.in[20], *w_ple_gate = args.in[21];
    bf16 *WINA = (bf16*)(ws + WS_WINA), *WOUTA = (bf16*)(ws + WS_WOUTA), *WINB = (bf16*)(ws + WS_WINB), *WOUTB = (bf16*)(ws + WS_WOUTB), *WUP = (bf16*)(ws + WS_WUP), *WDOWN = (bf16*)(ws + WS_WDOWN), *WG = (bf16*)(ws + WS_WG), *WP = (bf16*)(ws + WS_WP);
    bf16 *PB = (bf16*)(ws + WS_PB), *XB = (bf16*)(ws + WS_XB), *X1B = (bf16*)(ws + WS_X1B), *X2B = (bf16*)(ws + WS_X2B), *QB = (bf16*)(ws + WS_QB), *OB = (bf16*)(ws + WS_OB), *QIB = (bf16*)(ws + WS_QIB);
    bf16 *KAP = (bf16*)(ws + WS_KAP), *VAP = (bf16*)(ws + WS_VAP), *KAS = (bf16*)(ws + WS_KAS), *VAS = (bf16*)(ws + WS_VAS), *KIP = (bf16*)(ws + WS_KIP), *KIS = (bf16*)(ws + WS_KIS), *HB = (bf16*)(ws + WS_H), *KBB = (bf16*)(ws + WS_KBB), *VBB = (bf16*)(ws + WS_VBB);
    float *WI = (float*)(ws + WS_WI), *RES = (float*)(ws + WS_RES), *Y0 = (float*)(ws + WS_Y0), *PW = (float*)(ws + WS_PW), *SCP = (float*)(ws + WS_SCP), *SCS = (float*)(ws + WS_SCS), *PART = (float*)(ws + WS_PART);
    int *IDX = (int*)(ws + WS_IDX), *CNT = (int*)(ws + WS_CNT);

    if (IN(0)) for (int rep_ = 0; rep_ < NREP(2); ++rep_) {
        transpose_job(C, w_in_a, DM, NINA, NINA_PAD, WINA); transpose_job(C, w_out_a, DM, DM, DM, WOUTA); transpose_job(C, w_in_b, DM, NINB, NINB, WINB); transpose_job(C, w_out_b, DM, DM, DM, WOUTB);
        for (int l = 0; l < 2; ++l) { transpose_job(C, w_up + (size_t)l * DM * DFF, DM, DFF, DFF, WUP + (size_t)l * DFF * DM); transpose_job(C, w_down + (size_t)l * DFF * DM, DFF, DM, DM, WDOWN + (size_t)l * DM * DFF);
            transpose_job(C, w_ple_gate + (size_t)l * DM * DM, DM, DM, DM, WG + (size_t)l * DM * DM); transpose_job(C, w_ple + (size_t)l * PLE * DM, PLE, DM, DM, WP + (size_t)l * DM * PLE); }
        cvt_job(C, x_prompt, XB, 1, MP * DM, 0, 0); cvt_job(C, x_sample, XB + (size_t)MP * DM, 1, MS * DM, 0, 0);
        for (int l = 0; l < 2; ++l) { cvt_job(C, p_prompt + (size_t)l * MP * PLE, PB + (size_t)l * MT * PLE, 1, MP * PLE, 0, 0); cvt_job(C, p_sample + (size_t)l * MS * PLE, PB + (size_t)l * MT * PLE + (size_t)MP * PLE, 1, MS * PLE, 0, 0); }
        cvt_job(C, cache_k_a, KAS, DECB, PAST * KVW, (size_t)PAST * KVW, (size_t)SALL * KVW); cvt_job(C, cache_v_a, VAS, DECB, PAST * KVW, (size_t)PAST * KVW, (size_t)SALL * KVW);
        cvt_job(C, cache_kidx_a, KIS, DECB, PAST * HD, (size_t)PAST * HD, (size_t)SALL * HD);
    }
    SEAM(0);
#define LAYER_BODY(l) do { \
        const int pb = (l == 0) ? 5 : 13; \
        if (l == 0) { \
            if (IN(1) && PH_ON(1)) { pg8::Gemm g{XB, WINA, MT, NINA_PAD, DM, DM}; pg8::StaticOrder S; S.init(MT, NINA_PAD, C.G, C.bx); \
                pg8::EpiInA E{QB, QIB, KAP, KIP, WI, out}; \
                pg8::gemm_phase<pg8::EpiInA, pg8::StaticOrder, true, true>(C.lds, g, S, E); if (NREP(0) > 1) { pg8::gemm_phase<pg8::EpiInA, pg8::StaticOrder, true, true>(C.lds, g, S, E); } } \
            SEAM(1); \
            if (IN(2) && PH_ON(2)) for (int rep_ = 0; rep_ < NREP2(1, 4); ++rep_) scores_phase(C, ctl + CW_QSC + 64 * rep_, QIB, KIP, KIS, WI, SCP, SCS); \
            SEAM(2); \
            if (IN(3) && PH_ON(3)) for (int rep_ = 0; rep_ < NREP2(1, 5); ++rep_) select_phase(C, SCP, SCS, IDX, CNT); \
            SEAM(3); \
            if (IN(4) && PH_ON(4)) for (int rep_ = 0; rep_ < NREP2(1, 6); ++rep_) sattn_phase(C, rel_bias, QB, KAP, VAP, KAS, VAS, IDX, CNT, OB); \
            SEAM(4); \
        } else { \
            if (IN(11) && PH_ON(11)) { pg8::Gemm g{XB, WINB, MT, NINB, DM, DM}; pg8::StaticOrder S; S.init(MT, NINB, C.G, C.bx); \
                pg8::EpiInB E{QB, KBB, out}; \
                pg8::gemm_phase<pg8::EpiInB, pg8::StaticOrder, true, true>(C.lds, g, S, E); if (NREP(0) > 1) { pg8::gemm_phase<pg8::EpiInB, pg8::StaticOrder, true, true>(C.lds, g, S, E); } } \
            SEAM(11); \
            if (IN(12) && PH_ON(12)) for (int rep_ = 0; rep_ < NREP(3); ++rep_) sbattn_phase(C, ctl + CW_QSB + 64 * rep_, QB, KBB, VBB, cache_k_b, cache_v_b, OB); \
            SEAM(12); \
        } \
        if (IN(pb) && PH_ON(pb)) { \
            { pg8::Gemm g{OB, l == 0 ? WOUTA : WOUTB, MP, DM, DM, DM}; pg8::StaticOrder S; S.init(MP, DM, C.G, C.bx); pg8::EpiResid E{l == 0 ? x_prompt : Y0, RES}; \
              GEMM2X((pg8::gemm_phase<pg8::EpiResid, pg8::StaticOrder, true, true>(C.lds, g, S, E))); } \
            { int ksl = 256; asm volatile("" : "+s"(ksl)); pg8::Gemm g{OB, l == 0 ? WOUTA : WOUTB, MT, DM, ksl, DM}; pg8::SplitOrder S{C.G, C.bx}; pg8::EpiPart E{PART}; \
              GEMM2X((pg8::gemm_phase<pg8::EpiPart, pg8::SplitOrder, true, true>(C.lds, g, S, E))); } } \
        SEAM(pb); \
        if (IN(pb + 1) && PH_ON(pb + 1)) ln_phase(C, RES, X1B, ln1_g + l * DM, ln1_b + l * DM, l == 0 ? x_sample - (size_t)MP * DM : Y0, PART); \
        SEAM(pb + 1); \
        if (IN(pb + 2) && PH_ON(pb + 2)) { pg8::Gemm g{X1B, WUP + (size_t)l * DFF * DM, MT, DFF, DM, DM}; pg8::StaticOrder S; S.init(MT, DFF, C.G, C.bx); \
            pg8::EpiSqRelu E{HB}; \
            GEMM2X((pg8::gemm_phase<pg8::EpiSqRelu, pg8::StaticOrder, true, true>(C.lds, g, S, E))); } \
        SEAM(pb + 2); \
        if (IN(pb + 3) && PH_ON(pb + 3)) { \
            { pg8::Gemm g{HB, WDOWN + (size_t)l * DM * DFF, MP, DM, DFF, DFF}; pg8::StaticOrder S; S.init(MP, DM, C.G, C.bx); pg8::EpiResid E{RES, RES}; \
              if (NREP(0) > 1) { pg8::EpiResid E2{RES, PW}; pg8::gemm_phase<pg8::EpiResid, pg8::StaticOrder, true, true>(C.lds, g, S, E2); } \
              pg8::gemm_phase<pg8::EpiResid, pg8::StaticOrder, true, true>(C.lds, g, S, E); } \
            { int ksl = 1024; asm volatile("" : "+s"(ksl)); pg8::Gemm g{HB, WDOWN + (size_t)l * DM * DFF, MT, DM, ksl, DFF}; pg8::SplitOrder S{C.G, C.bx}; pg8::EpiPart E{PART}; \
              GEMM2X((pg8::gemm_phase<pg8::EpiPart, pg8::SplitOrder, true, true>(C.lds, g, S, E))); } } \
        SEAM(pb + 3); \
        if (IN(pb + 4) && PH_ON(pb + 4)) ln_phase(C, RES, X2B, ln2_g + l * DM, ln2_b + l * DM, RES, PART); \
        SEAM(pb + 4); \
        if (IN(pb + 5) && PH_ON(pb + 5)) { \
            if (MK_GATE_PART & 1) { int kple = PLE; asm volatile("" : "+s"(kple)); pg8::Gemm g{PB + (size_t)l * MT * PLE, WP + (size_t)l * DM * PLE, MT, DM, kple, PLE}; pg8::StaticOrder S; S.init(MT, DM, C.G, C.bx); \
              pg8::EpiStoreF32 E{PW}; \
              pg8::gemm_phase<pg8::EpiStoreF32, pg8::StaticOrder, true, true>(C.lds, g, S, E); if (NREP(0) > 1) { pg8::gemm_phase<pg8::EpiStoreF32, pg8::StaticOrder, true, true>(C.lds, g, S, E); } } \
            VM_WAIT(); __syncthreads(); \
            if (MK_GATE_PART & 2) { pg8::Gemm g{X2B, WG + (size_t)l * DM * DM, MT, DM, DM, DM}; pg8::StaticOrder S; S.init(MT, DM, C.G, C.bx); \
              pg8::EpiGate E{RES, PW, l == 0 ? Y0 : out + O_Y, l == 0 ? XB : (bf16*)nullptr}; \
              pg8::gemm_phase<pg8::EpiGate, pg8::StaticOrder, true, true>(C.lds, g, S, E); if (NREP(0) > 1) { pg8::gemm_phase<pg8::EpiGate, pg8::StaticOrder, true, true>(C.lds, g, S, E); } } \
        } \
        SEAM(pb + 5); \
    } while (0)
    LAYER_BODY(0);
    LAYER_BODY(1);
#undef LAYER_BODY
#undef IN
#undef SEAM
}

extern "C" void kernel_launch(void* const* d_in, const int* in_sizes, int n_in, void* d_out, int out_size, void* d_ws, size_t ws_size, hipStream_t stream) {
    static int grid = 0;
    if (grid == 0) {
        if (n_in != 22 || out_size != (int)O_END || ws_size < WS_END) { fprintf(stderr, "kernel_launch: unexpected shapes (n_in %d, out %d, ws %zu)\n", n_in, out_size, ws_size); grid = -1; return; }
        int dev = 0, cus = 0;
        if (hipGetDevice(&dev) != hipSuccess || hipDeviceGetAttribute(&cus, hipDeviceAttributeMultiprocessorCount, dev) != hipSuccess) { grid = -1; return; }
        if (hipFuncSetAttribute((const void*)mk_fwd, hipFuncAttributeMaxDynamicSharedMemorySize, LDS_BYTES) != hipSuccess) { fprintf(stderr, "kernel_launch: hipFuncSetAttribute failed\n"); grid = -1; return; }
        int per_cu = 0;
        if (hipOccupancyMaxActiveBlocksPerMultiprocessor(&per_cu, (const void*)mk_fwd, NTHREADS, LDS_BYTES) != hipSuccess || per_cu < 1) fprintf(stderr, "kernel_launch: occupancy query reports %d\n", per_cu);
        (void)hipGetLastError();
        grid = cus - (cus % 8);
        if (grid < 8) grid = 8;
    }
    if (grid < 0) return;
    if (hipMemsetAsync((char*)d_ws + WS_CTL, 0, CTL_ZERO_BYTES, stream) != hipSuccess) return;
    Args a{};
    for (int i = 0; i < 22; ++i) a.in[i] = (const float*)d_in[i];
    a.out = (float*)d_out; a.ws = (unsigned char*)d_ws;
#if MK_PER_PHASE
    for (int p = 0; p < NPH; ++p) { a.ph_lo = p; a.ph_hi = p + 1; hipLaunchKernelGGL(mk_fwd, dim3(grid), dim3(NTHREADS), LDS_BYTES, stream, a); }
#else
    a.ph_lo = 0; a.ph_hi = NPH;
    hipLaunchKernelGGL(mk_fwd, dim3(grid), dim3(NTHREADS), LDS_BYTES, stream, a);
#endif
}
```

Baseline: 5.958 ms.

## Store layer-0 attention K/V in FP8 and add prefetching and LN row pairing

Layer-0 sparse-attention keys and values, from both the prompt projection and the converted past cache, are now written and gathered as FP8 instead of bf16. The attention kernel dequantizes them to bf16 on the fly before the dot products. This halves gather bandwidth in the top-k attention phase but loses precision in K/V. The change also prefetches the next indexer key tile in the scores phase, processes two rows per wave in the layernorm phase, relaxes epilogue compiler fences, and adds DPP/permlane reduction helpers plus NREP-gated probe paths (a null epilogue and a spare buffer).

```diff
diff --git a/kernel.hip b/kernel.hip
--- a/kernel.hip
+++ b/kernel.hip
@@ -28,15 +28,17 @@
 constexpr size_t WS_PB = 210 * MiB, WS_XB = 228 * MiB, WS_X1B = 296 * MiB, WS_X2B = 364 * MiB, WS_QB = 432 * MiB, WS_OB = 500 * MiB, WS_QIB = 568 * MiB;
 constexpr size_t WS_KAP = 636 * MiB, WS_VAP = 652 * MiB, WS_KAS = 668 * MiB, WS_VAS = 733 * MiB, WS_KIP = 798 * MiB, WS_KIS = 802 * MiB, WS_WI = 819 * MiB;
 constexpr size_t WS_IDX = 821 * MiB, WS_CNT = 838 * MiB, WS_RES = 840 * MiB, WS_Y0 = 976 * MiB, WS_PW = 1112 * MiB, WS_H = 1248 * MiB;
-constexpr size_t WS_SCP = 1248 * MiB  , WS_SCS = 1760 * MiB, WS_PART = 1778 * MiB  , WS_END = 1842 * MiB;
+constexpr size_t WS_SCP = 1248 * MiB  , WS_SCS = 1760 * MiB, WS_PART = 1778 * MiB  , WS_PBUF = 1842 * MiB  , WS_END = 1978 * MiB;
 static_assert(WS_WINA + (size_t)NINA_PAD * DM * 2 <= WS_WOUTA && WS_PB + (size_t)2 * MT * PLE * 2 <= WS_XB && WS_XB + (size_t)MT * DM * 2 <= WS_X1B && WS_KAS + (size_t)DECB * SALL * KVW * 2 <= WS_VAS
               && WS_KIS + (size_t)DECB * SALL * HD * 2 <= WS_WI && WS_WI + (size_t)MT * 16 * 4 <= WS_IDX && WS_IDX + (size_t)MT * TOPK * 4 <= WS_CNT && WS_RES + (size_t)MT * DM * 4 <= WS_Y0
-              && WS_H + (size_t)MT * DFF * 2 <= WS_SCS && WS_SCP + (size_t)MP * SEQ * 4 <= WS_SCS && WS_SCS + (size_t)MS * SALL * 4 <= WS_PART && WS_PART + (size_t)8 * MS * DM * 4 <= WS_END, "d_ws map");
+              && WS_H + (size_t)MT * DFF * 2 <= WS_SCS && WS_SCP + (size_t)MP * SEQ * 4 <= WS_SCS && WS_SCS + (size_t)MS * SALL * 4 <= WS_PART && WS_PART + (size_t)8 * MS * DM * 4 <= WS_PBUF && WS_PBUF + (size_t)8 * 8704 * 1024 * 2 <= WS_END && WS_END <= 2048 * MiB, "d_ws map");
 constexpr size_t WS_KBB = WS_QIB, WS_VBB = WS_KAP;
 static_assert(WS_VBB + (size_t)MT * DM * 2 <= WS_KIP, "VBB overlay");
 constexpr size_t D_VBB = (WS_VBB - WS_KBB) / 2;
-constexpr size_t D_VAP = (WS_VAP - WS_KAP) / 2, D_KAS = (WS_KAS - WS_KAP) / 2, D_VAS = (WS_VAS - WS_KAP) / 2, D_KIS = (WS_KIS - WS_KIP) / 2;
+constexpr size_t D_VAP = WS_VAP - WS_KAP, D_KAS = WS_KAS - WS_KAP, D_VAS = WS_VAS - WS_KAP;
+constexpr size_t D_KIS = (WS_KIS - WS_KIP) / 2;
 constexpr int CW_BAR = 4096;
+constexpr int CW_QSA = 12288;
 constexpr int CW_QSB = 8448;
 constexpr int CW_QSC = 8192;
 
@@ -96,26 +98,33 @@
 #define PG8_EPI_LOOP(...) \
     _Pragma("unroll") for (int ai = 0; ai < 2; ++ai) _Pragma("unroll") for (int m = 0; m < 4; ++m) { const int row = u.pm * BM + ai * HALF + wr * 64 + m * 16 + fr; \
         _Pragma("unroll") for (int bj = 0; bj < 2; ++bj) { const int cl = bj * HALF + wc * 32 + 8 * fq; const f32x4 v0 = acc[ai][bj][m][0], v1 = acc[ai][bj][m][1]; __VA_ARGS__ } }
+#ifndef PG8_EPI_FENCE
+#define PG8_EPI_FENCE(m) (((m) & 3) == 3)
+#endif
 #define PG8_EPI_LOOP_F(...) \
     _Pragma("unroll") for (int ai = 0; ai < 2; ++ai) _Pragma("unroll") for (int m = 0; m < 4; ++m) { const int row = u.pm * BM + ai * HALF + wr * 64 + m * 16 + fr; \
-        _Pragma("unroll") for (int bj = 0; bj < 2; ++bj) { const int cl = bj * HALF + wc * 32 + 8 * fq; const f32x4 v0 = acc[ai][bj][m][0], v1 = acc[ai][bj][m][1]; __VA_ARGS__ } asm volatile("" ::: "memory"); }
-
+        _Pragma("unroll") for (int bj = 0; bj < 2; ++bj) { const int cl = bj * HALF + wc * 32 + 8 * fq; const f32x4 v0 = acc[ai][bj][m][0], v1 = acc[ai][bj][m][1]; __VA_ARGS__ } if (PG8_EPI_FENCE(m)) asm volatile("" ::: "memory"); }
+
+__device__ __forceinline__ void st_fp8x8(unsigned char* p, const f32x4& a, const f32x4& b) { int lo = 0, hi = 0;
+    lo = __builtin_amdgcn_cvt_pk_fp8_f32(a[0], a[1], lo, false); lo = __builtin_amdgcn_cvt_pk_fp8_f32(a[2], a[3], lo, true);
+    hi = __builtin_amdgcn_cvt_pk_fp8_f32(b[0], b[1], hi, false); hi = __builtin_amdgcn_cvt_pk_fp8_f32(b[2], b[3], hi, true);
+    typedef unsigned u32x2 __attribute__((ext_vector_type(2))); *(u32x2*)p = (u32x2){(unsigned)lo, (unsigned)hi}; }
 struct EpiInA {
     static constexpr bool PERM = true, AFTER_DRAIN = false;
-    bf16_t *Q, *QI, *KAP, *KIP; float* WI; float* out;
+    bf16_t *Q, *QI, *KIP; unsigned char* KA8; float* WI; float* out;
     __device__ __forceinline__ void operator()(const f32x4 (&acc)[2][2][4][2], const Unit& u, int wr, int wc, int fr, int fq) const {
         const int pn = u.pn; const bool samp = u.pm >= 64;
-        float* fb = nullptr; bf16_t* bb; int ld; bool remap = false;
+        float* fb = nullptr; bf16_t* bb = nullptr; unsigned char* b8 = nullptr; int ld; bool remap = false;
         if (pn < 8) { bb = Q + pn * BM; ld = ::DM; }
         else if (pn < 12) { const bool isv = pn >= 10; const int c0 = (pn & 1) * BM; ld = ::KVW; remap = samp;
             fb = out + (samp ? (isv ? ::O_VAS : ::O_KAS) - (size_t)::MP * ::KVW : (isv ? ::O_VAP : ::O_KAP)) + c0;
-            bb = KAP + (samp ? (isv ? ::D_VAS : ::D_KAS) : (isv ? ::D_VAP : (size_t)0)) + c0; }
+            b8 = KA8 + (samp ? (isv ? ::D_VAS : ::D_KAS) : (isv ? ::D_VAP : (size_t)0)) + c0; }
         else if (pn < 20) { bb = QI + (pn - 12) * BM; ld = ::DM; }
         else { ld = ::HD; remap = samp; fb = out + (samp ? ::O_KIS - (size_t)::MP * ::HD : ::O_KIP); bb = KIP + (samp ? ::D_KIS : (size_t)0); }
         PG8_EPI_LOOP(
             const int rs = row - ::MP; const size_t brow = remap ? ((size_t)(rs >> 6) * ::SALL + ::PAST + (rs & 63)) : (size_t)row;
             if (pn == 20 && cl >= 128) { if (cl < 144) st_f32x8(WI + (size_t)row * 16 + (cl - 128), v0 * ::WI_SCALE, v1 * ::WI_SCALE); }
-            else { if (fb) st_f32x8(fb + (size_t)row * ld + cl, v0, v1); st_bf16x8(bb + brow * ld + cl, v0, v1); }
+            else { if (fb) st_f32x8(fb + (size_t)row * ld + cl, v0, v1); if (b8) st_fp8x8(b8 + brow * ld + cl, v0, v1); else st_bf16x8(bb + brow * ld + cl, v0, v1); }
         )
     }
 };
@@ -190,6 +199,14 @@
             const f32x4 y0 = *(const f32x4*)(X2 + off) + sig(v0) * *(const f32x4*)(PW + off), y1 = *(const f32x4*)(X2 + off + 4) + sig(v1) * *(const f32x4*)(PW + off + 4);
             st_f32x8(Y + off, y0, y1); if (YB) st_bf16x8(YB + off, y0, y1);
         )
+    }
+};
+struct EpiNull {
+    static constexpr bool PERM = true, AFTER_DRAIN = false;
+    bf16_t* H;
+    __device__ __forceinline__ void operator()(const f32x4 (&acc)[2][2][4][2], const Unit& u, int wr, int wc, int fr, int fq) const {
+        const int pn = u.pn;
+        PG8_EPI_LOOP( if (v0[0] == 1.2345e38f && v1[3] == -7.7e37f) st_bf16x8(H + (size_t)row * ::DFF + pn * BM + cl, v0, v1); )
     }
 };
 template <class Epi, class Sched, bool ALIGN_EPI = false, bool SP2 = false>
@@ -432,37 +449,59 @@
     }
 }
 
+__device__ __forceinline__ void cvt8_job(const Ctx& C, const float* src, unsigned char* dst, int nseg, int seglen, size_t sstride, size_t dstride) {
+    const int vps = seglen / 8; const long total = (long)nseg * vps; const long NGT = (long)C.G * NTHREADS;
+    for (long i0 = (long)C.bx * NTHREADS + C.tid; i0 < total; i0 += 4 * NGT) {
+        f32x4 a[4], b[4]; size_t doff[4]; bool ok[4];
+#pragma unroll
+        for (int u = 0; u < 4; ++u) { const long i = i0 + u * NGT; ok[u] = i < total; const long ii = ok[u] ? i : i0; const int seg = (int)(ii / vps), off = (int)(ii % vps) * 8;
+            a[u] = *(const f32x4*)(src + seg * sstride + off); b[u] = *(const f32x4*)(src + seg * sstride + off + 4); doff[u] = seg * dstride + off; }
+#pragma unroll
+        for (int u = 0; u < 4; ++u) if (ok[u]) { int lo = 0, hi = 0;
+            lo = __builtin_amdgcn_cvt_pk_fp8_f32(a[u].x, a[u].y, lo, false); lo = __builtin_amdgcn_cvt_pk_fp8_f32(a[u].z, a[u].w, lo, true);
+            hi = __builtin_amdgcn_cvt_pk_fp8_f32(b[u].x, b[u].y, hi, false); hi = __builtin_amdgcn_cvt_pk_fp8_f32(b[u].z, b[u].w, hi, true);
+            *(v2u*)(dst + doff[u]) = (v2u){(unsigned)lo, (unsigned)hi}; }
+    }
+}
+
 __device__ __forceinline__ float wave_sum(float v) {
 #pragma unroll
     for (int o = 1; o < 64; o <<= 1) v += __shfl_xor(v, o);
     return v;
 }
-__device__ __forceinline__ void ln_phase(const Ctx& C, float* RES, bf16* XO, const float* g, const float* b, const float* xs, const float* PART) {
-    for (int row = C.gw; row < MT; row += C.NGW) {
-        f32x4* xr = (f32x4*)(RES + (size_t)row * DM) + C.lane;
-        f32x4 v[8]; float s = 0.f;
-        if (row < MP) {
-#pragma unroll
-            for (int j = 0; j < 8; ++j) v[j] = xr[64 * j];
-        } else {
-            const f32x4* xp = (const f32x4*)(xs + (size_t)row * DM) + C.lane;
-#pragma unroll
-            for (int j = 0; j < 8; ++j) v[j] = xp[64 * j] * ALPHA;
+__device__ __forceinline__ void ln_load_row(int row, int lane, const float* RES, const float* xs, const float* PART, f32x4 (&v)[8]) {
+    if (row < MP) { const f32x4* xr = (const f32x4*)(RES + (size_t)row * DM) + lane;
+#pragma unroll
+        for (int j = 0; j < 8; ++j) v[j] = xr[64 * j];
+    } else { const f32x4* xp = (const f32x4*)(xs + (size_t)row * DM) + lane;
+#pragma unroll
+        for (int j = 0; j < 8; ++j) v[j] = xp[64 * j] * ALPHA;
 #pragma unroll 2
-            for (int ks = 0; ks < 8; ++ks) { const f32x4* pp = (const f32x4*)(PART + ((size_t)ks * MS + (row - MP)) * DM) + C.lane;
-#pragma unroll
-                for (int j = 0; j < 8; ++j) v[j] += pp[64 * j]; }
-        }
-#pragma unroll
-        for (int j = 0; j < 8; ++j) s += (v[j].x + v[j].y) + (v[j].z + v[j].w);
-        const float mean = wave_sum(s) * (1.f / DM); float s2 = 0.f;
-#pragma unroll
-        for (int j = 0; j < 8; ++j) { v[j] = v[j] - mean; s2 += (v[j].x * v[j].x + v[j].y * v[j].y) + (v[j].z * v[j].z + v[j].w * v[j].w); }
-        const float rstd = 1.f / sqrtf(wave_sum(s2) * (1.f / DM) + LN_EPS);
-        v2u* o8 = (v2u*)(XO + (size_t)row * DM) + C.lane;
-#pragma unroll
-        for (int j = 0; j < 8; ++j) { const f32x4 gg = ((const f32x4*)g)[C.lane + 64 * j], bb = ((const f32x4*)b)[C.lane + 64 * j]; const f32x4 y = v[j] * rstd * gg + bb;
-            xr[64 * j] = y; v2u w; w.x = pk2(y.x, y.y); w.y = pk2(y.z, y.w); o8[64 * j] = w; }
+        for (int ks = 0; ks < 8; ++ks) { const f32x4* pp = (const f32x4*)(PART + ((size_t)ks * MS + (row - MP)) * DM) + lane;
+#pragma unroll
+            for (int j = 0; j < 8; ++j) v[j] += pp[64 * j]; } }
+}
+__device__ __forceinline__ void ln_finish_row(int row, int lane, f32x4 (&v)[8], const float* g, const float* b, float* ROUT, bf16* XO) {
+    float s = 0.f;
+#pragma unroll
+    for (int j = 0; j < 8; ++j) s += (v[j].x + v[j].y) + (v[j].z + v[j].w);
+    const float mean = wave_sum(s) * (1.f / DM); float s2 = 0.f;
+#pragma unroll
+    for (int j = 0; j < 8; ++j) { v[j] = v[j] - mean; s2 += (v[j].x * v[j].x + v[j].y * v[j].y) + (v[j].z * v[j].z + v[j].w * v[j].w); }
+    const float rstd = 1.f / sqrtf(wave_sum(s2) * (1.f / DM) + LN_EPS);
+    f32x4* xo = (f32x4*)(ROUT + (size_t)row * DM) + lane; v2u* o8 = (v2u*)(XO + (size_t)row * DM) + lane;
+#pragma unroll
+    for (int j = 0; j < 8; ++j) { const f32x4 gg = ((const f32x4*)g)[lane + 64 * j], bb = ((const f32x4*)b)[lane + 64 * j]; const f32x4 y = v[j] * rstd * gg + bb;
+        xo[64 * j] = y; v2u w; w.x = pk2(y.x, y.y); w.y = pk2(y.z, y.w); o8[64 * j] = w; }
+}
+__device__ __forceinline__ void ln_phase(const Ctx& C, float* RES, bf16* XO, const float* g, const float* b, const float* xs, const float* PART, float* ROUT) {
+    for (int row = C.gw; row < MT; row += 2 * C.NGW) {
+        const int row2 = row + C.NGW; const bool two = row2 < MT;
+        f32x4 va[8], vb[8];
+        ln_load_row(row, C.lane, RES, xs, PART, va);
+        if (two) ln_load_row(row2, C.lane, RES, xs, PART, vb);
+        ln_finish_row(row, C.lane, va, g, b, ROUT, XO);
+        if (two) ln_finish_row(row2, C.lane, vb, g, b, ROUT, XO);
     }
 }
 
@@ -488,12 +527,16 @@
         { const int qq = C.tid >> 4, h2 = C.tid & 15; wl[qq * 17 + h2] = WI[(size_t)(row0 + qq) * 16 + h2]; }
         __syncthreads();
         const LAS unsigned char* qb = C.lds + q * SC_QPITCH + hh * 16;
+        bf16x8 kf[8];
+        if (C.wave < ntiles) { const bf16* kp = KI + (size_t)(s_begin + C.wave * 32 + q) * HD + 8 * hh;
+#pragma unroll
+            for (int kk = 0; kk < 8; ++kk) kf[kk] = *(const bf16x8*)(kp + 16 * kk); }
         for (int ti = C.wave; ti < ntiles; ti += NWAVES) {
             const int s0 = s_begin + ti * 32;
-            const bf16* kp = KI + (size_t)(s0 + q) * HD + 8 * hh;
-            bf16x8 kf[8];
-#pragma unroll
-            for (int kk = 0; kk < 8; ++kk) kf[kk] = *(const bf16x8*)(kp + 16 * kk);
+            bf16x8 kn[8];
+            { const int tn = (ti + NWAVES < ntiles) ? ti + NWAVES : ti; const bf16* kp = KI + (size_t)(s_begin + tn * 32 + q) * HD + 8 * hh;
+#pragma unroll
+              for (int kk = 0; kk < 8; ++kk) kn[kk] = *(const bf16x8*)(kp + 16 * kk); }
             f32x16 acc;
 #pragma unroll
             for (int r = 0; r < 16; ++r) acc[r] = 0.f;
@@ -510,6 +553,8 @@
             float* sp = SC + (size_t)q * stride + s0 + 4 * hh;
 #pragma unroll
             for (int g = 0; g < 4; ++g) *(f32x4*)(sp + 8 * g) = (f32x4){acc[4 * g], acc[4 * g + 1], acc[4 * g + 2], acc[4 * g + 3]};
+#pragma unroll
+            for (int kk = 0; kk < 8; ++kk) kf[kk] = kn[kk];
         }
         __syncthreads();
     }
@@ -585,12 +630,27 @@
     const int lg = 31 - __builtin_clz((unsigned)(n * n));
     const int large = 2 + lg; return ret + (large < 15 ? large : 15);
 }
+#define DPPF(v, ctrl) __builtin_bit_cast(float, __builtin_amdgcn_mov_dpp(__builtin_bit_cast(int, (v)), (ctrl), 0xF, 0xF, true))
+__device__ __forceinline__ float wave_sum_dpp(float v) { v += DPPF(v, 0xB1); v += DPPF(v, 0x4E); v += DPPF(v, 0x141); v += DPPF(v, 0x140);
+    const int b = __builtin_bit_cast(int, v);
+    return (__builtin_bit_cast(float, __builtin_amdgcn_readlane(b, 0)) + __builtin_bit_cast(float, __builtin_amdgcn_readlane(b, 16))) + (__builtin_bit_cast(float, __builtin_amdgcn_readlane(b, 32)) + __builtin_bit_cast(float, __builtin_amdgcn_readlane(b, 48))); }
+__device__ __forceinline__ float wave_max_dpp(float v) { v = __builtin_fmaxf(v, DPPF(v, 0xB1)); v = __builtin_fmaxf(v, DPPF(v, 0x4E)); v = __builtin_fmaxf(v, DPPF(v, 0x141)); v = __builtin_fmaxf(v, DPPF(v, 0x140));
+    const int b = __builtin_bit_cast(int, v);
+    return __builtin_fmaxf(__builtin_fmaxf(__builtin_bit_cast(float, __builtin_amdgcn_readlane(b, 0)), __builtin_bit_cast(float, __builtin_amdgcn_readlane(b, 16))), __builtin_fmaxf(__builtin_bit_cast(float, __builtin_amdgcn_readlane(b, 32)), __builtin_bit_cast(float, __builtin_amdgcn_readlane(b, 48)))); }
+__device__ __forceinline__ float sum_x16_x32(float x) {
+    { const auto r = __builtin_amdgcn_permlane16_swap(__float_as_uint(x), __float_as_uint(x), false, false); x = __uint_as_float(r[0]) + __uint_as_float(r[1]); }
+    { const auto r = __builtin_amdgcn_permlane32_swap(__float_as_uint(x), __float_as_uint(x), false, false); x = __uint_as_float(r[0]) + __uint_as_float(r[1]); }
+    return x; }
 __device__ __forceinline__ float dpp_quad_sum(float t) {
     t += __builtin_bit_cast(float, __builtin_amdgcn_mov_dpp(__builtin_bit_cast(int, t), 0xB1, 0xF, 0xF, true));
     t += __builtin_bit_cast(float, __builtin_amdgcn_mov_dpp(__builtin_bit_cast(int, t), 0x4E, 0xF, 0xF, true));
     return t;
 }
-__device__ __forceinline__ void sattn_task(int row, int g, int qpos, const bf16* Kb, const bf16* Vb, int cnt, const int* ip, const bf16* QB, bf16* OB,
+__device__ __forceinline__ float dot2bf8(unsigned w8, bool hi, unsigned q, float c) {
+    const bf16x2_t kb = hi ? __builtin_amdgcn_cvt_scalef32_pk_bf16_fp8(w8, 1.0f, true) : __builtin_amdgcn_cvt_scalef32_pk_bf16_fp8(w8, 1.0f, false);
+    return __builtin_amdgcn_fdot2_f32_bf16(kb, __builtin_bit_cast(bf16x2_t, q), c, false);
+}
+__device__ __forceinline__ void sattn_task(int row, int g, int qpos, const unsigned char* Kb, const unsigned char* Vb, int cnt, const int* ip, const bf16* QB, bf16* OB,
                                            LAS int* idxl, LAS float* lg, const LAS float* biasl, int lane) {
 #pragma unroll
     for (int k = 0; k < 4; ++k) { const int j = lane + 64 * k; const int v = ip[j]; idxl[j] = (j < cnt) ? v : 0; }
@@ -602,16 +662,20 @@
 #pragma unroll
           for (int i = 0; i < 4; ++i) { const v4u a = *(const v4u*)(qp + hq * HD + 8 * i); qreg[hq][4 * i] = a.x; qreg[hq][4 * i + 1] = a.y; qreg[hq][4 * i + 2] = a.z; qreg[hq][4 * i + 3] = a.w; } }
     LDS_WAIT();
-#define SA_QK_LOAD(KD, B) do { _Pragma("unroll") for (int rr = 0; rr < 4; ++rr) { const int key = idxl[16 * (4 * (B) + rr) + kq]; const bf16* kp = Kb + (size_t)key * KVW + 32 * c4; \
-        _Pragma("unroll") for (int i = 0; i < 4; ++i) KD[rr][i] = *(const v4u*)(kp + 8 * i); } } while (0)
-#define SA_QK_COMP(KD, B) do { _Pragma("unroll") for (int rr = 0; rr < 4; ++rr) { float s[4]; \
+#define SA_QK_LOAD(KD, B) do { _Pragma("unroll") for (int rr = 0; rr < 8; ++rr) { const int key = idxl[16 * (8 * (B) + rr) + kq]; const unsigned char* kp = Kb + (unsigned)(key * KVW + 32 * c4); \
+        KD[rr][0] = *(const v4u*)kp; KD[rr][1] = *(const v4u*)(kp + 16); } } while (0)
+#define SA_QK_COMP(KD, B) do { _Pragma("unroll") for (int rr = 0; rr < 8; ++rr) { float s[4]; \
         _Pragma("unroll") for (int hq = 0; hq < 4; ++hq) { float t = 0.f; \
-            _Pragma("unroll") for (int i = 0; i < 4; ++i) { t = dot2bf(KD[rr][i].x, qreg[hq][4 * i], t); t = dot2bf(KD[rr][i].y, qreg[hq][4 * i + 1], t); t = dot2bf(KD[rr][i].z, qreg[hq][4 * i + 2], t); t = dot2bf(KD[rr][i].w, qreg[hq][4 * i + 3], t); } \
+            _Pragma("unroll") for (int i = 0; i < 2; ++i) { \
+                t = dot2bf8(KD[rr][i].x, false, qreg[hq][8 * i], t);     t = dot2bf8(KD[rr][i].x, true, qreg[hq][8 * i + 1], t); \
+                t = dot2bf8(KD[rr][i].y, false, qreg[hq][8 * i + 2], t); t = dot2bf8(KD[rr][i].y, true, qreg[hq][8 * i + 3], t); \
+                t = dot2bf8(KD[rr][i].z, false, qreg[hq][8 * i + 4], t); t = dot2bf8(KD[rr][i].z, true, qreg[hq][8 * i + 5], t); \
+                t = dot2bf8(KD[rr][i].w, false, qreg[hq][8 * i + 6], t); t = dot2bf8(KD[rr][i].w, true, qreg[hq][8 * i + 7], t); } \
             s[hq] = dpp_quad_sum(t); } \
         const float sv = c4 == 0 ? s[0] : c4 == 1 ? s[1] : c4 == 2 ? s[2] : s[3]; \
-        lg[(16 * (4 * (B) + rr) + kq) * 4 + c4] = sv; } } while (0)
-    { v4u kdA[4][4], kdB[4][4];
-      SA_QK_LOAD(kdA, 0); SA_QK_LOAD(kdB, 1); SA_QK_COMP(kdA, 0); SA_QK_LOAD(kdA, 2); SA_QK_COMP(kdB, 1); SA_QK_LOAD(kdB, 3); SA_QK_COMP(kdA, 2); SA_QK_COMP(kdB, 3); }
+        lg[(16 * (8 * (B) + rr) + kq) * 4 + c4] = sv; } } while (0)
+    { v4u kdA[8][2], kdB[8][2];
+      SA_QK_LOAD(kdA, 0); SA_QK_LOAD(kdB, 1); SA_QK_COMP(kdA, 0); SA_QK_COMP(kdB, 1); }
 #undef SA_QK_LOAD
 #undef SA_QK_COMP
     LDS_WAIT();
@@ -623,13 +687,11 @@
         for (int hq = 0; hq < 4; ++hq) l[k][hq] = valid ? l4[hq] * QK_SCALE + b4[hq] : -INFINITY; }
     LDS_WAIT();
 #pragma unroll
-    for (int hq = 0; hq < 4; ++hq) { float m = __builtin_fmaxf(__builtin_fmaxf(l[0][hq], l[1][hq]), __builtin_fmaxf(l[2][hq], l[3][hq]));
-#pragma unroll
-        for (int o = 1; o < 64; o <<= 1) m = __builtin_fmaxf(m, __shfl_xor(m, o));
+    for (int hq = 0; hq < 4; ++hq) { const float m = wave_max_dpp(__builtin_fmaxf(__builtin_fmaxf(l[0][hq], l[1][hq]), __builtin_fmaxf(l[2][hq], l[3][hq])));
         float sum = 0.f;
 #pragma unroll
         for (int k = 0; k < 4; ++k) { l[k][hq] = __expf(l[k][hq] - m); sum += l[k][hq]; }
-        sum = wave_sum(sum); const float inv = 1.0f / sum;
+        sum = wave_sum_dpp(sum); const float inv = 1.0f / sum;
 #pragma unroll
         for (int k = 0; k < 4; ++k) l[k][hq] *= inv; }
 #pragma unroll
@@ -641,12 +703,12 @@
     for (int hq = 0; hq < 4; ++hq)
 #pragma unroll
         for (int i = 0; i < 4; ++i) o[hq][i] = (f32x2){0.f, 0.f};
-    const bf16* vp = Vb + 8 * dc;
-#define SA_PV_LOAD(W, B) do { _Pragma("unroll") for (int u = 0; u < 16; ++u) { const int key = idxl[64 * (B) + 4 * u + ks]; W[u] = *(const v4u*)(vp + (size_t)key * KVW); } } while (0)
+    const unsigned char* vp = Vb + 8 * dc;
+#define SA_PV_LOAD(W, B) do { _Pragma("unroll") for (int u = 0; u < 16; ++u) { const int key = idxl[64 * (B) + 4 * u + ks]; W[u] = *(const v2u*)(vp + (unsigned)(key * KVW)); } } while (0)
 #define SA_PV_COMP(W, B) do { _Pragma("unroll") for (int u = 0; u < 16; ++u) { const f32x4 p4 = *(const LAS f32x4*)(lg + 4 * (64 * (B) + 4 * u + ks)); \
-        const f32x2 v0 = (f32x2){bf_lo(W[u].x), bf_hi(W[u].x)}, v1 = (f32x2){bf_lo(W[u].y), bf_hi(W[u].y)}, v2 = (f32x2){bf_lo(W[u].z), bf_hi(W[u].z)}, v3 = (f32x2){bf_lo(W[u].w), bf_hi(W[u].w)}; \
+        const f32x2 v0 = __builtin_amdgcn_cvt_pk_f32_fp8((int)W[u].x, false), v1 = __builtin_amdgcn_cvt_pk_f32_fp8((int)W[u].x, true), v2 = __builtin_amdgcn_cvt_pk_f32_fp8((int)W[u].y, false), v3 = __builtin_amdgcn_cvt_pk_f32_fp8((int)W[u].y, true); \
         _Pragma("unroll") for (int hq = 0; hq < 4; ++hq) { const float ph = p4[hq]; o[hq][0] += ph * v0; o[hq][1] += ph * v1; o[hq][2] += ph * v2; o[hq][3] += ph * v3; } } } while (0)
-    { v4u wA[16], wB[16];
+    { v2u wA[16], wB[16];
       SA_PV_LOAD(wA, 0); SA_PV_LOAD(wB, 1); SA_PV_COMP(wA, 0); SA_PV_LOAD(wA, 2); SA_PV_COMP(wB, 1); SA_PV_LOAD(wB, 3); SA_PV_COMP(wA, 2); SA_PV_COMP(wB, 3); }
 #undef SA_PV_LOAD
 #undef SA_PV_COMP
@@ -654,22 +716,22 @@
 #pragma unroll
     for (int hq = 0; hq < 4; ++hq) { unsigned pk[4];
 #pragma unroll
-        for (int i = 0; i < 4; ++i) { float x = o[hq][i].x, y = o[hq][i].y; x += __shfl_xor(x, 16); x += __shfl_xor(x, 32); y += __shfl_xor(y, 16); y += __shfl_xor(y, 32); pk[i] = pk2(x, y); }
+        for (int i = 0; i < 4; ++i) pk[i] = pk2(sum_x16_x32(o[hq][i].x), sum_x16_x32(o[hq][i].y));
         if (ks == hq) st = (v4u){pk[0], pk[1], pk[2], pk[3]}; }
     *(v4u*)(OB + (size_t)row * DM + (4 * g + ks) * HD + 8 * dc) = st;
     LDS_WAIT();
 }
-__device__ __forceinline__ void sattn_phase(const Ctx& C, const float* rel_bias, const bf16* QB, const bf16* KAP, const bf16* VAP, const bf16* KAS, const bf16* VAS, const int* IDX, const int* CNT, bf16* OB) {
+__device__ __forceinline__ void sattn_phase(const Ctx& C, const float* rel_bias, const bf16* QB, const unsigned char* KA8, const int* IDX, const int* CNT, bf16* OB) {
     LAS float* biasl = (LAS float*)C.lds;
     LAS int* idxl = (LAS int*)(C.lds + 2048 + C.wave * 5120); LAS float* lg = (LAS float*)(C.lds + 2048 + C.wave * 5120 + 1024);
     if (C.tid < 512) biasl[C.tid] = rel_bias[C.tid];
     __syncthreads();
     const int x8 = C.bx & 7, g = x8 & 3, par = x8 >> 2, wi = (C.bx >> 3) * NWAVES + C.wave, nw = (C.G >> 3) * NWAVES;
     for (int k = wi; k < SEQ + 512; k += nw) {
-        if (k < SEQ) { const int row = par * SEQ + k;
-            sattn_task(row, g, k, KAP + (size_t)par * SEQ * KVW + g * HD, VAP + (size_t)par * SEQ * KVW + g * HD, CNT[row], IDX + (size_t)row * TOPK, QB, OB, idxl, lg, biasl, C.lane); }
-        else { const int j = k - SEQ, b = 2 * (j >> 6) + par, i = j & 63, row = MP + b * DECS + i;
-            sattn_task(row, g, PAST + i, KAS + (size_t)b * SALL * KVW + g * HD, VAS + (size_t)b * SALL * KVW + g * HD, CNT[row], IDX + (size_t)row * TOPK, QB, OB, idxl, lg, biasl, C.lane); }
+        if (k < SEQ) { const int row = par * SEQ + k; const unsigned char* kt = KA8 + (size_t)par * SEQ * KVW + g * HD;
+            sattn_task(row, g, k, kt, kt + D_VAP, CNT[row], IDX + (size_t)row * TOPK, QB, OB, idxl, lg, biasl, C.lane); }
+        else { const int j = k - SEQ, b = 2 * (j >> 6) + par, i = j & 63, row = MP + b * DECS + i; const unsigned char* kt = KA8 + (size_t)b * SALL * KVW + g * HD;
+            sattn_task(row, g, PAST + i, kt + D_KAS, kt + D_VAS, CNT[row], IDX + (size_t)row * TOPK, QB, OB, idxl, lg, biasl, C.lane); }
     }
 }
 
@@ -786,8 +848,8 @@
     const float *ln1_g = args.in[14], *ln1_b = args.in[15], *ln2_g = args.in[16], *ln2_b = args.in[17], *w_up = args.in[18], *w_down = args.in[19], *w_ple = args.in[20], *w_ple_gate = args.in[21];
     bf16 *WINA = (bf16*)(ws + WS_WINA), *WOUTA = (bf16*)(ws + WS_WOUTA), *WINB = (bf16*)(ws + WS_WINB), *WOUTB = (bf16*)(ws + WS_WOUTB), *WUP = (bf16*)(ws + WS_WUP), *WDOWN = (bf16*)(ws + WS_WDOWN), *WG = (bf16*)(ws + WS_WG), *WP = (bf16*)(ws + WS_WP);
     bf16 *PB = (bf16*)(ws + WS_PB), *XB = (bf16*)(ws + WS_XB), *X1B = (bf16*)(ws + WS_X1B), *X2B = (bf16*)(ws + WS_X2B), *QB = (bf16*)(ws + WS_QB), *OB = (bf16*)(ws + WS_OB), *QIB = (bf16*)(ws + WS_QIB);
-    bf16 *KAP = (bf16*)(ws + WS_KAP), *VAP = (bf16*)(ws + WS_VAP), *KAS = (bf16*)(ws + WS_KAS), *VAS = (bf16*)(ws + WS_VAS), *KIP = (bf16*)(ws + WS_KIP), *KIS = (bf16*)(ws + WS_KIS), *HB = (bf16*)(ws + WS_H), *KBB = (bf16*)(ws + WS_KBB), *VBB = (bf16*)(ws + WS_VBB);
-    float *WI = (float*)(ws + WS_WI), *RES = (float*)(ws + WS_RES), *Y0 = (float*)(ws + WS_Y0), *PW = (float*)(ws + WS_PW), *SCP = (float*)(ws + WS_SCP), *SCS = (float*)(ws + WS_SCS), *PART = (float*)(ws + WS_PART);
+    unsigned char* KA8 = ws + WS_KAP; bf16 *KIP = (bf16*)(ws + WS_KIP), *KIS = (bf16*)(ws + WS_KIS), *HB = (bf16*)(ws + WS_H), *KBB = (bf16*)(ws + WS_KBB), *VBB = (bf16*)(ws + WS_VBB);
+    float *WI = (float*)(ws + WS_WI), *RES = (float*)(ws + WS_RES), *Y0 = (float*)(ws + WS_Y0), *PW = (float*)(ws + WS_PW), *SCP = (float*)(ws + WS_SCP), *SCS = (float*)(ws + WS_SCS), *PART = (float*)(ws + WS_PART); bf16* PBUF = (bf16*)(ws + WS_PBUF);
     int *IDX = (int*)(ws + WS_IDX), *CNT = (int*)(ws + WS_CNT);
 
     if (IN(0)) for (int rep_ = 0; rep_ < NREP(2); ++rep_) {
@@ -796,7 +858,7 @@
             transpose_job(C, w_ple_gate + (size_t)l * DM * DM, DM, DM, DM, WG + (size_t)l * DM * DM); transpose_job(C, w_ple + (size_t)l * PLE * DM, PLE, DM, DM, WP + (size_t)l * DM * PLE); }
         cvt_job(C, x_prompt, XB, 1, MP * DM, 0, 0); cvt_job(C, x_sample, XB + (size_t)MP * DM, 1, MS * DM, 0, 0);
         for (int l = 0; l < 2; ++l) { cvt_job(C, p_prompt + (size_t)l * MP * PLE, PB + (size_t)l * MT * PLE, 1, MP * PLE, 0, 0); cvt_job(C, p_sample + (size_t)l * MS * PLE, PB + (size_t)l * MT * PLE + (size_t)MP * PLE, 1, MS * PLE, 0, 0); }
-        cvt_job(C, cache_k_a, KAS, DECB, PAST * KVW, (size_t)PAST * KVW, (size_t)SALL * KVW); cvt_job(C, cache_v_a, VAS, DECB, PAST * KVW, (size_t)PAST * KVW, (size_t)SALL * KVW);
+        cvt8_job(C, cache_k_a, KA8 + D_KAS, DECB, PAST * KVW, (size_t)PAST * KVW, (size_t)SALL * KVW); cvt8_job(C, cache_v_a, KA8 + D_VAS, DECB, PAST * KVW, (size_t)PAST * KVW, (size_t)SALL * KVW);
         cvt_job(C, cache_kidx_a, KIS, DECB, PAST * HD, (size_t)PAST * HD, (size_t)SALL * HD);
     }
     SEAM(0);
@@ -804,14 +866,14 @@
         const int pb = (l == 0) ? 5 : 13; \
         if (l == 0) { \
             if (IN(1) && PH_ON(1)) { pg8::Gemm g{XB, WINA, MT, NINA_PAD, DM, DM}; pg8::StaticOrder S; S.init(MT, NINA_PAD, C.G, C.bx); \
-                pg8::EpiInA E{QB, QIB, KAP, KIP, WI, out}; \
+                pg8::EpiInA E{QB, QIB, KIP, KA8, WI, out}; \
                 pg8::gemm_phase<pg8::EpiInA, pg8::StaticOrder, true, true>(C.lds, g, S, E); if (NREP(0) > 1) { pg8::gemm_phase<pg8::EpiInA, pg8::StaticOrder, true, true>(C.lds, g, S, E); } } \
             SEAM(1); \
             if (IN(2) && PH_ON(2)) for (int rep_ = 0; rep_ < NREP2(1, 4); ++rep_) scores_phase(C, ctl + CW_QSC + 64 * rep_, QIB, KIP, KIS, WI, SCP, SCS); \
             SEAM(2); \
             if (IN(3) && PH_ON(3)) for (int rep_ = 0; rep_ < NREP2(1, 5); ++rep_) select_phase(C, SCP, SCS, IDX, CNT); \
             SEAM(3); \
-            if (IN(4) && PH_ON(4)) for (int rep_ = 0; rep_ < NREP2(1, 6); ++rep_) sattn_phase(C, rel_bias, QB, KAP, VAP, KAS, VAS, IDX, CNT, OB); \
+            if (IN(4) && PH_ON(4)) for (int rep_ = 0; rep_ < NREP2(1, 6); ++rep_) sattn_phase(C, rel_bias, QB, KA8, IDX, CNT, OB); \
             SEAM(4); \
         } else { \
             if (IN(11) && PH_ON(11)) { pg8::Gemm g{XB, WINB, MT, NINB, DM, DM}; pg8::StaticOrder S; S.init(MT, NINB, C.G, C.bx); \
@@ -827,11 +889,13 @@
             { int ksl = 256; asm volatile("" : "+s"(ksl)); pg8::Gemm g{OB, l == 0 ? WOUTA : WOUTB, MT, DM, ksl, DM}; pg8::SplitOrder S{C.G, C.bx}; pg8::EpiPart E{PART}; \
               GEMM2X((pg8::gemm_phase<pg8::EpiPart, pg8::SplitOrder, true, true>(C.lds, g, S, E))); } } \
         SEAM(pb); \
-        if (IN(pb + 1) && PH_ON(pb + 1)) ln_phase(C, RES, X1B, ln1_g + l * DM, ln1_b + l * DM, l == 0 ? x_sample - (size_t)MP * DM : Y0, PART); \
+        if (IN(pb + 1) && PH_ON(pb + 1)) { if (NREP(9) > 1) ln_phase(C, RES, X2B, ln1_g + l * DM, ln1_b + l * DM, l == 0 ? x_sample - (size_t)MP * DM : Y0, PART, PW); ln_phase(C, RES, X1B, ln1_g + l * DM, ln1_b + l * DM, l == 0 ? x_sample - (size_t)MP * DM : Y0, PART, RES); } \
         SEAM(pb + 1); \
         if (IN(pb + 2) && PH_ON(pb + 2)) { pg8::Gemm g{X1B, WUP + (size_t)l * DFF * DM, MT, DFF, DM, DM}; pg8::StaticOrder S; S.init(MT, DFF, C.G, C.bx); \
             pg8::EpiSqRelu E{HB}; \
-            GEMM2X((pg8::gemm_phase<pg8::EpiSqRelu, pg8::StaticOrder, true, true>(C.lds, g, S, E))); } \
+            GEMM2X((pg8::gemm_phase<pg8::EpiSqRelu, pg8::StaticOrder, true, true>(C.lds, g, S, E))); \
+            if (NREP(7) > 1) { pg8::gemm_phase<pg8::EpiSqRelu, pg8::StaticOrder, true, true>(C.lds, g, S, E); } \
+            if (NREP(8) > 1) { pg8::EpiNull E0{HB}; pg8::gemm_phase<pg8::EpiNull, pg8::StaticOrder, true, true>(C.lds, g, S, E0); } } \
         SEAM(pb + 2); \
         if (IN(pb + 3) && PH_ON(pb + 3)) { \
             { pg8::Gemm g{HB, WDOWN + (size_t)l * DM * DFF, MP, DM, DFF, DFF}; pg8::StaticOrder S; S.init(MP, DM, C.G, C.bx); pg8::EpiResid E{RES, RES}; \
@@ -840,7 +904,7 @@
             { int ksl = 1024; asm volatile("" : "+s"(ksl)); pg8::Gemm g{HB, WDOWN + (size_t)l * DM * DFF, MT, DM, ksl, DFF}; pg8::SplitOrder S{C.G, C.bx}; pg8::EpiPart E{PART}; \
               GEMM2X((pg8::gemm_phase<pg8::EpiPart, pg8::SplitOrder, true, true>(C.lds, g, S, E))); } } \
         SEAM(pb + 3); \
-        if (IN(pb + 4) && PH_ON(pb + 4)) ln_phase(C, RES, X2B, ln2_g + l * DM, ln2_b + l * DM, RES, PART); \
+        if (IN(pb + 4) && PH_ON(pb + 4)) { if (NREP(9) > 1) ln_phase(C, RES, X1B, ln2_g + l * DM, ln2_b + l * DM, RES, PART, PW); ln_phase(C, RES, X2B, ln2_g + l * DM, ln2_b + l * DM, RES, PART, RES); } \
         SEAM(pb + 4); \
         if (IN(pb + 5) && PH_ON(pb + 5)) { \
             if (MK_GATE_PART & 1) { int kple = PLE; asm volatile("" : "+s"(kple)); pg8::Gemm g{PB + (size_t)l * MT * PLE, WP + (size_t)l * DM * PLE, MT, DM, kple, PLE}; pg8::StaticOrder S; S.init(MT, DM, C.G, C.bx); \
```

Result: faster. 5.829 ms (-2.2%).
